# Kernel tuning notes

Hardware: AMD Instinct MI355X
Metric: run time of the kernel (lower is better)

## Reference

```python
"""Two-layer hybrid decoder trunk (interleaved + parallel token mixers).

Layer 0 (even): macaron half-SwiGLU -> [multi-scale causal pooling mixer || chunked causal
spatial-gating mixer] as parallel head groups of one combined projection -> half-SwiGLU.
Layer 1 (odd):  macaron half-SwiGLU -> S5 complex-diagonal MIMO SSM (associative scan) + GLU
-> half-SwiGLU.
Every sub-layer: RMSNorm -> adaLN shift/scale from c -> f -> RMSNorm -> gated residual add.

Inputs:  x (BATCH, SEQ, D_MODEL) float32, c (BATCH, D_MODEL) float32, plus weights.
Output:  (BATCH, SEQ, D_MODEL).
"""
import math
import jax, jax.numpy as jnp
from jax import lax

D_MODEL = 1024
BATCH = 8
SEQ = 2048
DEPTH = 2

F32 = jnp.float32
EPS = 1e-6
N_SUB = 3
D_FF = ((8 * D_MODEL // 3 + 127) // 128) * 128
FFN_RES_WEIGHT = 0.5
D_MIX = D_MODEL
POOL_WINDOWS = (2, 4, 8, 16)
N_POOL = len(POOL_WINDOWS)
POOL_WIDTH = D_MIX // 2
POOL_GD = POOL_WIDTH // N_POOL
SGU_WIDTH = D_MIX // 2
SGU_HEADS = 4
SGU_HD = SGU_WIDTH // SGU_HEADS
CHUNK = 128
SSM_WIDTH = D_MIX
SSM_GROUP = 16
SSM_GROUPS = SSM_WIDTH // SSM_GROUP
SSM_STATE = 64
DT_MIN = 1e-3
DT_MAX = 1e-1
N_EVEN = (DEPTH + 1) // 2
N_ODD = DEPTH // 2


def rmsnorm(x, g):
    xf = x.astype(F32)
    y = xf * lax.rsqrt(jnp.mean(xf * xf, axis=-1, keepdims=True) + EPS)
    return (y * g.astype(F32)).astype(x.dtype)


def sublayer(x, fn, mod_k, g_pre, g_post, res_weight):
    shift, scale, gate = mod_k[:, 0, None, :], mod_k[:, 1, None, :], mod_k[:, 2, None, :]
    h = rmsnorm(x, g_pre) * (1.0 + scale) + shift
    y = rmsnorm(fn(h), g_post)
    return x + res_weight * gate * y


def swiglu(h, w_in, w_out):
    a, b = jnp.split(h @ w_in, 2, axis=-1)
    return (jax.nn.silu(a) * b) @ w_out


def pool_mixer(a, w_group, ch_scale):
    s_len = a.shape[1]
    cs = jnp.cumsum(a.astype(F32), axis=1)
    pos = jnp.arange(1, s_len + 1, dtype=F32)[None, :, None]
    diffs = []
    for g, w in enumerate(POOL_WINDOWS):
        sl = slice(g * POOL_GD, (g + 1) * POOL_GD)
        c_g = cs[..., sl]
        lagged = jnp.pad(c_g, ((0, 0), (w, 0), (0, 0)))[:, :s_len]
        mean = (c_g - lagged) / jnp.minimum(pos, float(w))
        diffs.append(mean - a[..., sl].astype(F32))
    d = jnp.stack(diffs, axis=2).astype(a.dtype)
    y = jnp.einsum('bsgi,gio->bsgo', d, w_group)
    return y.reshape(a.shape) * ch_scale


def sgu_mixer(z, ln_g, ln_b, w_s, b_s):
    u, v = jnp.split(z, 2, axis=-1)
    bsz, s_len, _ = u.shape
    vf = v.astype(F32).reshape(bsz, s_len, SGU_HEADS, SGU_HD)
    mu = jnp.mean(vf, axis=-1, keepdims=True)
    var = jnp.mean(jnp.square(vf - mu), axis=-1, keepdims=True)
    vn = ((vf - mu) * lax.rsqrt(var + EPS)).reshape(bsz, s_len, SGU_WIDTH) * ln_g + ln_b
    vn = vn.astype(u.dtype).reshape(bsz, s_len // CHUNK, CHUNK, SGU_HEADS, SGU_HD)
    causal = jnp.tril(jnp.ones((CHUNK, CHUNK), dtype=bool))
    w = jnp.where(causal[None], w_s, 0.0)
    s = jnp.einsum('hts,bcshd->bcthd', w, vn) + b_s.T[None, None, :, :, None]
    return u * s.reshape(bsz, s_len, SGU_WIDTH)


def s5_mixer(u, lam_re, lam_im, b_re, b_im, c_re, c_im, d_skip, log_dt, w_glu):
    bsz, s_len, _ = u.shape
    lam = lax.complex(lam_re.astype(F32), lam_im.astype(F32))
    dt = jnp.exp(log_dt.astype(F32))[:, None]
    lam_bar = jnp.exp(lam * dt)
    bmat = lax.complex(b_re.astype(F32), b_im.astype(F32))
    b_bar = ((lam_bar - 1.0) / lam)[..., None] * bmat
    cmat = lax.complex(c_re.astype(F32), c_im.astype(F32))
    uf = u.astype(F32)
    ug = uf.reshape(bsz, s_len, SSM_GROUPS, SSM_GROUP).astype(jnp.complex64)
    bu = jnp.einsum('gpn,bsgn->bsgp', b_bar, ug)
    a_seq = jnp.broadcast_to(lam_bar, (1, s_len) + lam_bar.shape)

    def combine(left, right):
        a_l, x_l = left
        a_r, x_r = right
        return a_r * a_l, a_r * x_l + x_r

    _, states = lax.associative_scan(combine, (a_seq, bu), axis=1)
    y = jnp.einsum('gnp,bsgp->bsgn', cmat, states).real.reshape(bsz, s_len, SSM_WIDTH)
    y = y + d_skip.astype(F32) * uf
    g = jax.nn.gelu(y).astype(u.dtype)
    a, b = jnp.split(g @ w_glu, 2, axis=-1)
    return a * jax.nn.sigmoid(b)


def setup_inputs(seed: int = 0) -> dict:
    key = jax.random.key(seed)
    ks = iter(jax.random.split(key, 32))

    def nrm(shape, scale):
        return jax.random.normal(next(ks), shape, F32) * scale

    D = D_MODEL
    x = nrm((BATCH, SEQ, D), 1.0)
    c = nrm((BATCH, D), 1.0)
    ada_w = nrm((DEPTH, D, N_SUB * 3 * D), 0.5 * D ** -0.5)
    ada_b = nrm((DEPTH, N_SUB * 3 * D), 0.02)
    norm_pre = 1.0 + nrm((DEPTH, N_SUB, D), 0.02)
    norm_post = 1.0 + nrm((DEPTH, N_SUB, D), 0.02)
    ffn_w_in = nrm((DEPTH, 2, D, 2 * D_FF), D ** -0.5)
    ffn_w_out = nrm((DEPTH, 2, D_FF, D), D_FF ** -0.5)
    ab_w_in = nrm((N_EVEN, D, POOL_WIDTH + 2 * SGU_WIDTH), D ** -0.5)
    pool_w = nrm((N_EVEN, N_POOL, POOL_GD, POOL_GD), POOL_GD ** -0.5)
    pool_scale = 1.0 + nrm((N_EVEN, POOL_WIDTH), 0.1)
    sgu_ln_g = 1.0 + nrm((N_EVEN, SGU_WIDTH), 0.02)
    sgu_ln_b = nrm((N_EVEN, SGU_WIDTH), 0.02)
    sgu_w = nrm((N_EVEN, SGU_HEADS, CHUNK, CHUNK), 0.5 * CHUNK ** -0.5)
    sgu_b = 1.0 + nrm((N_EVEN, SGU_HEADS, CHUNK), 0.02)
    ab_w_out = nrm((N_EVEN, POOL_WIDTH + SGU_WIDTH, D), (POOL_WIDTH + SGU_WIDTH) ** -0.5)
    ssm_w_in = nrm((N_ODD, D, SSM_WIDTH), D ** -0.5)
    n_idx = jnp.arange(SSM_STATE, dtype=F32)
    ssm_lam_re = -0.5 + nrm((N_ODD, SSM_GROUPS, SSM_STATE), 0.01)
    ssm_lam_im = jnp.pi * n_idx + nrm((N_ODD, SSM_GROUPS, SSM_STATE), 0.01)
    ssm_b_re = nrm((N_ODD, SSM_GROUPS, SSM_STATE, SSM_GROUP), (2 * SSM_GROUP) ** -0.5)
    ssm_b_im = nrm((N_ODD, SSM_GROUPS, SSM_STATE, SSM_GROUP), (2 * SSM_GROUP) ** -0.5)
    ssm_c_re = nrm((N_ODD, SSM_GROUPS, SSM_GROUP, SSM_STATE), SSM_STATE ** -0.5)
    ssm_c_im = nrm((N_ODD, SSM_GROUPS, SSM_GROUP, SSM_STATE), SSM_STATE ** -0.5)
    ssm_d = nrm((N_ODD, SSM_WIDTH), 1.0)
    ssm_log_dt = jax.random.uniform(next(ks), (N_ODD, SSM_GROUPS), F32,
                                    math.log(DT_MIN), math.log(DT_MAX))
    ssm_w_glu = nrm((N_ODD, SSM_WIDTH, 2 * D), SSM_WIDTH ** -0.5)
    return {'x': x, 'c': c, 'ada_w': ada_w, 'ada_b': ada_b,
            'norm_pre': norm_pre, 'norm_post': norm_post,
            'ffn_w_in': ffn_w_in, 'ffn_w_out': ffn_w_out,
            'ab_w_in': ab_w_in, 'pool_w': pool_w, 'pool_scale': pool_scale,
            'sgu_ln_g': sgu_ln_g, 'sgu_ln_b': sgu_ln_b, 'sgu_w': sgu_w, 'sgu_b': sgu_b,
            'ab_w_out': ab_w_out, 'ssm_w_in': ssm_w_in,
            'ssm_lam_re': ssm_lam_re, 'ssm_lam_im': ssm_lam_im,
            'ssm_b_re': ssm_b_re, 'ssm_b_im': ssm_b_im,
            'ssm_c_re': ssm_c_re, 'ssm_c_im': ssm_c_im,
            'ssm_d': ssm_d, 'ssm_log_dt': ssm_log_dt, 'ssm_w_glu': ssm_w_glu}


def reference(x, c, ada_w, ada_b, norm_pre, norm_post, ffn_w_in, ffn_w_out,
              ab_w_in, pool_w, pool_scale, sgu_ln_g, sgu_ln_b, sgu_w, sgu_b, ab_w_out,
              ssm_w_in, ssm_lam_re, ssm_lam_im, ssm_b_re, ssm_b_im, ssm_c_re, ssm_c_im,
              ssm_d, ssm_log_dt, ssm_w_glu):
    cond = jax.nn.silu(c)
    for l in range(DEPTH):
        mod = (cond @ ada_w[l] + ada_b[l]).reshape(-1, N_SUB, 3, D_MODEL)
        i = l // 2

        x = sublayer(x, lambda h: swiglu(h, ffn_w_in[l, 0], ffn_w_out[l, 0]),
                     mod[:, 0], norm_pre[l, 0], norm_post[l, 0], FFN_RES_WEIGHT)

        if l % 2 == 0:
            def mix(h):
                z = h @ ab_w_in[i]
                y_a = pool_mixer(z[..., :POOL_WIDTH], pool_w[i], pool_scale[i])
                y_b = sgu_mixer(jax.nn.gelu(z[..., POOL_WIDTH:]), sgu_ln_g[i], sgu_ln_b[i],
                                sgu_w[i], sgu_b[i])
                return jnp.concatenate([y_a, y_b], axis=-1) @ ab_w_out[i]
        else:
            def mix(h):
                return s5_mixer(h @ ssm_w_in[i], ssm_lam_re[i], ssm_lam_im[i],
                                ssm_b_re[i], ssm_b_im[i], ssm_c_re[i], ssm_c_im[i],
                                ssm_d[i], ssm_log_dt[i], ssm_w_glu[i])
        x = sublayer(x, mix, mod[:, 1], norm_pre[l, 1], norm_post[l, 1], 1.0)

        x = sublayer(x, lambda h: swiglu(h, ffn_w_in[l, 1], ffn_w_out[l, 1]),
                     mod[:, 2], norm_pre[l, 2], norm_post[l, 2], FFN_RES_WEIGHT)
    return x
```

## Files before the change

### kernel.hip

```cpp
#include <hip/hip_runtime.h>
#include <hip/hip_cooperative_groups.h>
#include <cstdio>
#include <cstdint>
namespace cg = cooperative_groups;
namespace pg8 {
#define PG8_LAS __attribute__((address_space(3)))
typedef unsigned short bf16_t;
typedef short bf16x8 __attribute__((ext_vector_type(8)));
typedef float f32x4 __attribute__((ext_vector_type(4)));
typedef unsigned u32x4 __attribute__((ext_vector_type(4)));
constexpr int BM = 256, BK = 64, HALF = 128, HTB = HALF * BK * 2  , STAGE_BYTES = 8 * HTB, NXCD = 8, WGM = 8;

__host__ __device__ __forceinline__ int lds_byte(int r, int c) { const int st = (r >> 4) * 2 + (c >> 5), rr = r & 15, cc = c & 31, ob = rr * 64 + cc * 2; return st * 1024 + (ob ^ (((ob >> 9) & 1) << 5)); }
__host__ __device__ __forceinline__ void stage_rc(int b, int& R, int& C) { const int st = b / 1024, sb = b % 1024, swz = sb ^ (((sb >> 9) & 1) << 5); R = (st >> 1) * 16 + swz / 64; C = (st & 1) * 32 + (swz % 64) / 2; }
__host__ __device__ __forceinline__ int perm32(int rho) { const int n = rho >> 4, i = rho & 15; return 8 * (i >> 2) + 4 * n + (i & 3); }

struct Unit { int pm, pn; };
struct Gemm { const bf16_t* A; const bf16_t* Bt; int M, N, K; };

struct StaticOrder {
    int nM, nN, nwg, G, c;
    __host__ __device__ void init(int M, int N, int G_, int c_) { nM = M / BM; nN = N / BM; nwg = nM * nN; G = G_; c = c_; }
    __host__ __device__ bool next(int i, Unit& u) const {
        const long L = (long)i * G + c; if (L >= nwg) return false;
        int wgid = (int)L; { const int q = nwg / NXCD, r = nwg % NXCD, xcd = wgid % NXCD, off = wgid / NXCD; wgid = (xcd < r ? xcd * (q + 1) : r * (q + 1) + (xcd - r) * q) + off; }
        const int nig = WGM * nN, gid = wgid / nig, fm = gid * WGM, gsz = (nM - fm) < WGM ? (nM - fm) : WGM;
        u.pm = fm + ((wgid % nig) % gsz); u.pn = (wgid % nig) / gsz; return true;
    }
    __device__ __forceinline__ void a_ready(const Unit&) const {}
    __device__ __forceinline__ void done(const Unit&) const {}
};

__device__ __forceinline__ unsigned cvt_pk_bf16(float lo, float hi) { unsigned r; asm volatile("v_cvt_pk_bf16_f32 %0, %1, %2" : "=v"(r) : "v"(lo), "v"(hi)); return r; }
typedef float f32x2 __attribute__((ext_vector_type(2)));
template <class Epi, class Sched, bool ALIGN_EPI = false, bool SP2 = false>
__device__ __forceinline__ void gemm_phase(PG8_LAS unsigned char* lds, const Gemm g, const Sched& S, const Epi& E, const int tid_in) {
    const int tid = tid_in, wid = __builtin_amdgcn_readfirstlane(tid >> 6), lane = tid & 63, wr = wid >> 2, wc = wid & 3, fr = lane & 15, fq = lane >> 4;
    const int K = g.K, nt = K / BK;
    unsigned voffA[2], voffB[2];
#pragma unroll
    for (int i = 0; i < 2; ++i) { int R, C; stage_rc(tid * 16 + i * 8192, R, C); const int Rb = Epi::PERM ? ((R & ~31) + perm32(R & 31)) : R;
        voffA[i] = (unsigned)(R * K + C) * 2u; voffB[i] = (unsigned)(Rb * K + C) * 2u; }
    const size_t kstep = (size_t)(BK * 2);
    const size_t hstep = (size_t)HALF * K * 2;
    const size_t tstep = 2 * hstep;
    const unsigned ldsw = (unsigned)wid * 1024u;
    const int aoff = lds_byte(wr * 64 + fr, fq * 8), boff = lds_byte(wc * 32 + fr, fq * 8);
#define PG8_SA(b, h) (((b) * 2 + (h)) * HTB)
#define PG8_SB(b, h) ((4 + (b) * 2 + (h)) * HTB)
#define PG8_STAGE(bufoff, gbase, voff) do { _Pragma("unroll") for (int _i = 0; _i < 2; ++_i) \
        __builtin_amdgcn_global_load_lds((const unsigned*)((const char*)(gbase) + (voff)[_i]), (PG8_LAS unsigned*)(lds + (bufoff) + ldsw + _i * 8192), 16, 0, 0); } while (0)
#define PG8_LDA(dst, b, h) do { _Pragma("unroll") for (int m = 0; m < 4; ++m) _Pragma("unroll") for (int k = 0; k < 2; ++k) dst[m][k] = *(const PG8_LAS bf16x8*)(lds + PG8_SA(b, h) + aoff + m * 2048 + k * 1024); } while (0)
#define PG8_LDB(dst, b, h) do { _Pragma("unroll") for (int n = 0; n < 2; ++n) _Pragma("unroll") for (int k = 0; k < 2; ++k) dst[n][k] = *(const PG8_LAS bf16x8*)(lds + PG8_SB(b, h) + boff + n * 2048 + k * 1024); } while (0)
#define PG8_MMA(ai, bj, At, Bt) do { __builtin_amdgcn_s_setprio(1); _Pragma("unroll") for (int m = 0; m < 4; ++m) _Pragma("unroll") for (int n = 0; n < 2; ++n) _Pragma("unroll") for (int k = 0; k < 2; ++k) \
        acc[ai][bj][m][n] = __builtin_amdgcn_mfma_f32_16x16x32_bf16(Bt[n][k], At[m][k], acc[ai][bj][m][n], 0, 0, 0); __builtin_amdgcn_s_setprio(0); } while (0)
#define PG8_WAIT_V(n) asm volatile("s_waitcnt vmcnt(" #n ")" ::: "memory")
#define PG8_WAIT_L(n) asm volatile("s_waitcnt lgkmcnt(" #n ")" ::: "memory")
#define PG8_BAR __builtin_amdgcn_s_barrier()
#define PG8_SCHED __builtin_amdgcn_sched_barrier(0)
    Unit cur, nxt; int ui = 0;
    if (!S.next(0, cur)) return;
    f32x4 acc[2][2][4][2];
#pragma unroll
    for (int a = 0; a < 2; ++a)
#pragma unroll
        for (int b = 0; b < 2; ++b)
#pragma unroll
            for (int m = 0; m < 4; ++m)
#pragma unroll
                for (int n = 0; n < 2; ++n) acc[a][b][m][n] = (f32x4){0.f, 0.f, 0.f, 0.f};
    bf16x8 At[4][2], B0[2][2], B1[2][2];
    const char* cA = (const char*)g.A + (size_t)cur.pm * tstep; const char* cB = (const char*)g.Bt + (size_t)cur.pn * tstep;
    S.a_ready(cur);
    if constexpr (SP2) {
        PG8_STAGE(PG8_SB(0, 0), cB, voffB); PG8_STAGE(PG8_SB(0, 1), cB + hstep, voffB); PG8_STAGE(PG8_SA(0, 0), cA, voffA); PG8_STAGE(PG8_SA(0, 1), cA + hstep, voffA);
        if (wr == 1) PG8_BAR;
        PG8_WAIT_V(2); PG8_BAR;
        PG8_STAGE(PG8_SB(1, 0), cB + kstep, voffB); PG8_STAGE(PG8_SA(1, 0), cA + kstep, voffA); PG8_STAGE(PG8_SB(1, 1), cB + hstep + kstep, voffB);
        PG8_WAIT_V(6); PG8_BAR;
    } else {
        PG8_STAGE(PG8_SB(0, 0), cB, voffB); PG8_STAGE(PG8_SA(0, 0), cA, voffA); PG8_STAGE(PG8_SB(0, 1), cB + hstep, voffB); PG8_STAGE(PG8_SA(0, 1), cA + hstep, voffA);
        if (wr == 1) PG8_BAR;
        PG8_WAIT_V(4); PG8_BAR;
        PG8_STAGE(PG8_SB(1, 0), cB + kstep, voffB); PG8_STAGE(PG8_SA(1, 0), cA + kstep, voffA); PG8_STAGE(PG8_SB(1, 1), cB + hstep + kstep, voffB);
        PG8_WAIT_V(6); PG8_BAR;
    }
    for (;;) {
        const bool has_next = S.next(ui + 1, nxt);
        const char* nA = has_next ? (const char*)g.A + (size_t)nxt.pm * tstep : cA; const char* nB = has_next ? (const char*)g.Bt + (size_t)nxt.pn * tstep : cB;
        for (int t = 0; t < nt; t += 2) {
            const bool last = (t == nt - 2);
            const char* a1 = cA + (size_t)(t + 1) * kstep;
            const char* a2 = last ? nA : cA + (size_t)(t + 2) * kstep; const char* b2 = last ? nB : cB + (size_t)(t + 2) * kstep;
            const char* a3 = a2 + kstep; const char* b3 = b2 + kstep;
            if (last && has_next) S.a_ready(nxt);
            if constexpr (SP2) {
            PG8_LDB(B0, 0, 0); PG8_LDB(B1, 0, 1); PG8_SCHED; PG8_LDA(At, 0, 0); PG8_STAGE(PG8_SA(1, 1), a1 + hstep, voffA);
            PG8_WAIT_V(8); PG8_WAIT_L(0); PG8_BAR; PG8_MMA(0, 0, At, B0); PG8_MMA(0, 1, At, B1); PG8_BAR; PG8_SCHED;
            PG8_LDA(At, 0, 1); PG8_STAGE(PG8_SB(0, 0), b2, voffB); PG8_STAGE(PG8_SB(0, 1), b2 + hstep, voffB); PG8_STAGE(PG8_SA(0, 0), a2, voffA);
            PG8_WAIT_V(8); PG8_WAIT_L(0); PG8_BAR; PG8_MMA(1, 0, At, B0); PG8_MMA(1, 1, At, B1); PG8_BAR; PG8_SCHED;
            PG8_LDB(B0, 1, 0); PG8_LDB(B1, 1, 1); PG8_SCHED; PG8_LDA(At, 1, 0); PG8_STAGE(PG8_SA(0, 1), a2 + hstep, voffA);
            PG8_WAIT_V(8); PG8_WAIT_L(0); PG8_BAR; PG8_MMA(0, 0, At, B0); PG8_MMA(0, 1, At, B1); PG8_BAR; PG8_SCHED;
            PG8_LDA(At, 1, 1); PG8_STAGE(PG8_SB(1, 0), b3, voffB); PG8_STAGE(PG8_SB(1, 1), b3 + hstep, voffB); PG8_STAGE(PG8_SA(1, 0), a3, voffA);
            PG8_WAIT_V(8); PG8_WAIT_L(0); PG8_BAR; PG8_MMA(1, 0, At, B0); PG8_MMA(1, 1, At, B1); PG8_BAR; PG8_SCHED;
            } else {
            PG8_LDB(B0, 0, 0); PG8_SCHED; PG8_LDA(At, 0, 0); PG8_STAGE(PG8_SA(1, 1), a1 + hstep, voffA);
            PG8_WAIT_L(8); PG8_BAR; PG8_WAIT_L(0); PG8_MMA(0, 0, At, B0); PG8_BAR; PG8_SCHED;
            PG8_LDB(B1, 0, 1); PG8_STAGE(PG8_SB(0, 0), b2, voffB);
            PG8_BAR; PG8_WAIT_L(0); PG8_MMA(0, 1, At, B1); PG8_BAR;
            PG8_LDA(At, 0, 1); PG8_STAGE(PG8_SA(0, 0), a2, voffA);
            PG8_BAR; PG8_WAIT_L(0); PG8_MMA(1, 0, At, B0); PG8_BAR; PG8_SCHED;
            PG8_STAGE(PG8_SB(0, 1), b2 + hstep, voffB);
            PG8_WAIT_V(6); PG8_BAR; PG8_MMA(1, 1, At, B1); PG8_BAR;
            PG8_LDB(B0, 1, 0); PG8_SCHED; PG8_LDA(At, 1, 0); PG8_STAGE(PG8_SA(0, 1), a2 + hstep, voffA);
            PG8_WAIT_L(8); PG8_BAR; PG8_WAIT_L(0); PG8_MMA(0, 0, At, B0); PG8_BAR; PG8_SCHED;
            PG8_LDB(B1, 1, 1); PG8_STAGE(PG8_SB(1, 0), b3, voffB);
            PG8_BAR; PG8_WAIT_L(0); PG8_MMA(0, 1, At, B1); PG8_BAR;
            PG8_LDA(At, 1, 1); PG8_STAGE(PG8_SA(1, 0), a3, voffA);
            PG8_BAR; PG8_WAIT_L(0); PG8_MMA(1, 0, At, B0); PG8_BAR; PG8_SCHED;
            PG8_STAGE(PG8_SB(1, 1), b3 + hstep, voffB);
            PG8_WAIT_V(6); PG8_BAR; PG8_MMA(1, 1, At, B1); PG8_BAR;
            }
        }
        if constexpr (ALIGN_EPI) { if (wr == 0) PG8_BAR; }
        if constexpr (!Epi::AFTER_DRAIN) { E(acc, cur, wr, wc, fr, fq); S.done(cur); }
        if (!has_next) break;
#pragma unroll
        for (int a = 0; a < 2; ++a)
#pragma unroll
            for (int b = 0; b < 2; ++b)
#pragma unroll
                for (int m = 0; m < 4; ++m)
#pragma unroll
                    for (int n = 0; n < 2; ++n) acc[a][b][m][n] = (f32x4){0.f, 0.f, 0.f, 0.f};
        cur = nxt; cA = nA; cB = nB; ++ui;
        if constexpr (ALIGN_EPI) { if (wr == 1) PG8_BAR; }
    }
    PG8_WAIT_V(0);
    if constexpr (!ALIGN_EPI) { if (wr == 0) PG8_BAR; }
    PG8_BAR;
    if constexpr (Epi::AFTER_DRAIN) { E.fused(acc, cur, wr, wc, fr, fq, lds, wid, lane); S.done(cur); }
#undef PG8_SA
#undef PG8_SB
#undef PG8_STAGE
#undef PG8_LDA
#undef PG8_LDB
#undef PG8_MMA
#undef PG8_WAIT_V
#undef PG8_WAIT_L
#undef PG8_BAR
#undef PG8_SCHED
}
}
using pg8::bf16_t; using pg8::bf16x8; using pg8::f32x4; using pg8::u32x4; using pg8::cvt_pk_bf16; using pg8::f32x2;
#define LAS __attribute__((address_space(3)))
typedef unsigned u32x2 __attribute__((ext_vector_type(2)));
#define XB_TMO      128
#define XB_XCNT(j)  (256  + 64 * (j))
#define XB_XSUB(j)  (1280 + 64 * (j))
#define XB_XGEN(j)  (2304 + 64 * (j))
#define XB_TOP      3328
#define XB_TOPGEN   3392
#define XCD_BAR_WORDS 3456
#define XB_SPIN_CAP (1u << 18)

__device__ __forceinline__ unsigned xb_ld(unsigned* p)              { return __hip_atomic_load(p, __ATOMIC_RELAXED, __HIP_MEMORY_SCOPE_AGENT); }
__device__ __forceinline__ unsigned xb_add(unsigned* p, unsigned v) { return __hip_atomic_fetch_add(p, v, __ATOMIC_RELAXED, __HIP_MEMORY_SCOPE_AGENT); }
__device__ __forceinline__ unsigned xb_xcc_id() { return (unsigned)__builtin_amdgcn_s_getreg((3 << 11) | 20) & 0xFu; }
#define XB_SPIN(cond, bar) do { unsigned _sp = 0; while (cond) { __builtin_amdgcn_s_sleep(1); \
    if ((++_sp & 255u) == 0u) { if (xb_ld(&(bar)[XB_TMO])) break; if (_sp > XB_SPIN_CAP) { atomicAdd(&(bar)[XB_TMO], 1u); break; } } } } while (0)

struct XcdBarrier {
    unsigned* bar; unsigned x;
    volatile LAS unsigned* st;
};

__device__ __forceinline__ XcdBarrier xcd_barrier_post(unsigned* bar, volatile LAS unsigned* st) {
    XcdBarrier b; b.bar = bar; b.x = xb_xcc_id(); b.st = st;
    if (threadIdx.x == 0) (void)xb_add(&bar[XB_XCNT(b.x)], 1u);
    return b;
}
__device__ __forceinline__ void xcd_barrier_complete(unsigned* bar, unsigned x, unsigned& nloc, unsigned& nx) {
    const unsigned G = gridDim.x * gridDim.y * gridDim.z;
    unsigned sum, cnt, mine, sp = 0u;
    for (;;) {
        sum = 0u; cnt = 0u; mine = 0u;
#pragma unroll
        for (unsigned j = 0; j < 16; ++j) { const unsigned c = xb_ld(&bar[XB_XCNT(j)]); sum += c; cnt += (c > 0u) ? 1u : 0u; mine = (j == x) ? c : mine; }
        if (sum == G) break;
        __builtin_amdgcn_s_sleep(1);
        if ((++sp & 255u) == 0u) { if (xb_ld(&bar[XB_TMO])) break; if (sp > XB_SPIN_CAP) { atomicAdd(&bar[XB_TMO], 1u); break; } }
    }
    nloc = mine > 0u ? mine : 1u; nx = cnt > 0u ? cnt : 1u;
}

__device__ __forceinline__ void xcd_barrier(const XcdBarrier& b) {
    asm volatile("s_waitcnt vmcnt(0)" ::: "memory");
    __syncthreads();
    if (threadIdx.x == 0) {
        unsigned* bar = b.bar;
        __builtin_amdgcn_s_waitcnt(0);
        unsigned nloc = b.st[0], nx = b.st[1];
        if (nloc == 0u) { xcd_barrier_complete(bar, b.x, nloc, nx); b.st[0] = nloc; b.st[1] = nx; }
        const unsigned old = xb_add(&bar[XB_XSUB(b.x)], 1u);
        const unsigned gen = old / nloc;
        if (old + 1u == (gen + 1u) * nloc) {
            __builtin_amdgcn_fence(__ATOMIC_RELEASE, "agent");
            asm volatile("s_waitcnt vmcnt(0)" ::: "memory");
            const unsigned og = xb_add(&bar[XB_TOP], 1u);
            const unsigned tg = og / nx;
            if (og + 1u == (tg + 1u) * nx) xb_add(&bar[XB_TOPGEN], 1u);
            else XB_SPIN(xb_ld(&bar[XB_TOPGEN]) == tg, bar);
            __builtin_amdgcn_fence(__ATOMIC_ACQUIRE, "agent");
            xb_add(&bar[XB_XGEN(b.x)], 1u);
            asm volatile("s_waitcnt vmcnt(0)" ::: "memory");
        } else {
            XB_SPIN(xb_ld(&bar[XB_XGEN(b.x)]) == gen, bar);
            __builtin_amdgcn_fence(__ATOMIC_ACQUIRE, "agent");
            asm volatile("s_waitcnt vmcnt(0)" ::: "memory");
        }
    }
    __syncthreads();
}


#ifndef MK_PER_PHASE
#define MK_PER_PHASE 0
#endif
#define PROBE_MASK 0u
#define PROBE_N 0
#define PROBE_SYNC 0

constexpr int T_ = 16384, D_ = 1024, DFF = 2816, SEQ = 2048;
constexpr float EPS = 1e-6f;
constexpr size_t MiB = 1u << 20;
constexpr size_t WS_MOD = 0, WS_BAR = 768 * 1024, WS_LAML = 1 * MiB, WS_MW = 2 * MiB, WS_V = 14 * MiB, WS_WIN = 18 * MiB, WS_WOUT = 62 * MiB, WS_ABIN = 84 * MiB,
                 WS_ABOUT = 87 * MiB, WS_SSMIN = 89 * MiB, WS_GLU = 91 * MiB, WS_SMALL = 95 * MiB, WS_H = 96 * MiB, WS_F = 128 * MiB, WS_ACT = 160 * MiB,
                 WS_END = 248 * MiB;
constexpr size_t WS_Z = WS_ACT, WS_YCAT = WS_ACT + 48 * MiB;
constexpr size_t WS_U = WS_ACT, WS_YI = WS_ACT + 32 * MiB, WS_XS = WS_ACT + 64 * MiB, WS_G = WS_H, WS_SST = WS_F;
constexpr int LDS_BYTES = 135168;
constexpr int NPH = 24;

struct Args { const float* in[26]; float* out; unsigned char* ws; int ph_lo, ph_hi; };

__device__ __forceinline__ float wave_sum(float v) {
#pragma unroll
    for (int o = 1; o < 64; o <<= 1) v += __shfl_xor(v, o);
    return v;
}
__device__ __forceinline__ float bf2f(unsigned b) { return __uint_as_float(b << 16); }
__device__ __forceinline__ unsigned f2bf(float f) { unsigned u = __float_as_uint(f); return (u + 0x7fffu + ((u >> 16) & 1u)) >> 16; }
__device__ __forceinline__ f32x4 ld4bf(const bf16_t* p) { const u32x2 v = *(const u32x2*)p; f32x4 r; r.x = __uint_as_float(v.x << 16); r.y = __uint_as_float(v.x & 0xffff0000u); r.z = __uint_as_float(v.y << 16); r.w = __uint_as_float(v.y & 0xffff0000u); return r; }
__device__ __forceinline__ void st4bf(bf16_t* p, f32x4 v) { u32x2 w; w.x = cvt_pk_bf16(v.x, v.y); w.y = cvt_pk_bf16(v.z, v.w); *(u32x2*)p = w; }
__device__ __forceinline__ float gelu_tanh(float x) { const float t = 1.5957691216f * (x + 0.044715f * x * x * x); return x * __builtin_amdgcn_rcpf(1.0f + __expf(-t)); }

template <int MODE> struct EpiGated {
    static constexpr bool PERM = true, AFTER_DRAIN = false;
    bf16_t* O; int ldc;
    __device__ __forceinline__ void operator()(const f32x4 (&acc)[2][2][4][2], const pg8::Unit& u, int wr, int wc, int fr, int fq) const {
        const int row0 = u.pm * 256 + wr * 64 + fr, col0 = u.pn * 128 + wc * 32 + 8 * fq;
#pragma unroll
        for (int ai = 0; ai < 2; ++ai)
#pragma unroll
            for (int m = 0; m < 4; ++m) {
                bf16_t* rowp = O + (size_t)(row0 + ai * 128 + m * 16) * ldc + col0;
                float v[8];
#pragma unroll
                for (int n = 0; n < 2; ++n)
#pragma unroll
                    for (int i = 0; i < 4; ++i) { const float a = acc[ai][0][m][n][i], b = acc[ai][1][m][n][i];
                        v[n * 4 + i] = (MODE == 0) ? a * b * __builtin_amdgcn_rcpf(1.0f + __expf(-a)) : a * __builtin_amdgcn_rcpf(1.0f + __expf(-b)); }
                u32x4 w; w.x = cvt_pk_bf16(v[0], v[1]); w.y = cvt_pk_bf16(v[2], v[3]); w.z = cvt_pk_bf16(v[4], v[5]); w.w = cvt_pk_bf16(v[6], v[7]);
                *(u32x4*)rowp = w;
            }
    }
};
struct EpiPlain {
    static constexpr bool PERM = true, AFTER_DRAIN = false;
    bf16_t* O; int ldc; int gelu_from;
    __device__ __forceinline__ void operator()(const f32x4 (&acc)[2][2][4][2], const pg8::Unit& u, int wr, int wc, int fr, int fq) const {
        const int row0 = u.pm * 256 + wr * 64 + fr, col0 = u.pn * 256 + wc * 32 + 8 * fq; const bool gl = u.pn >= gelu_from;
#pragma unroll
        for (int ai = 0; ai < 2; ++ai)
#pragma unroll
            for (int m = 0; m < 4; ++m) {
                bf16_t* rowp = O + (size_t)(row0 + ai * 128 + m * 16) * ldc + col0;
#pragma unroll
                for (int bj = 0; bj < 2; ++bj) { f32x4 v0 = acc[ai][bj][m][0], v1 = acc[ai][bj][m][1];
                    if (gl) {
#pragma unroll
                        for (int i = 0; i < 4; ++i) { v0[i] = gelu_tanh(v0[i]); v1[i] = gelu_tanh(v1[i]); } }
                    u32x4 w; w.x = cvt_pk_bf16(v0[0], v0[1]); w.y = cvt_pk_bf16(v0[2], v0[3]); w.z = cvt_pk_bf16(v1[0], v1[1]); w.w = cvt_pk_bf16(v1[2], v1[3]);
                    *(u32x4*)(rowp + bj * 128) = w; }
            }
    }
};

struct TItem { const float* src; bf16_t* dst; int N, K; };
__device__ __forceinline__ TItem t_decode(const Args& a, unsigned char* ws, int r) {
    constexpr int I_IN = 16 * 176, I_OUT = 44 * 32, I_ABIN = 16 * 48, I_SQ = 16 * 32;
    const float* W; bf16_t* WT; int K, N, mode = 0;
    if (r < 4 * I_IN) { const int w = r / I_IN; r -= w * I_IN; W = a.in[6] + (size_t)w * 1024 * 5632; K = 1024; N = 5632; WT = (bf16_t*)(ws + WS_WIN) + (size_t)w * 5632 * 1024; mode = 1; }
    else if ((r -= 4 * I_IN) < 4 * I_OUT) { const int w = r / I_OUT; r -= w * I_OUT; W = a.in[7] + (size_t)w * 2816 * 1024; K = 2816; N = 1024; WT = (bf16_t*)(ws + WS_WOUT) + (size_t)w * 1024 * 2816; }
    else if ((r -= 4 * I_OUT) < I_ABIN) { W = a.in[8]; K = 1024; N = 1536; WT = (bf16_t*)(ws + WS_ABIN); }
    else if ((r -= I_ABIN) < I_SQ) { W = a.in[15]; K = 1024; N = 1024; WT = (bf16_t*)(ws + WS_ABOUT); }
    else if ((r -= I_SQ) < I_SQ) { W = a.in[16]; K = 1024; N = 1024; WT = (bf16_t*)(ws + WS_SSMIN); }
    else { r -= I_SQ; W = a.in[25]; K = 1024; N = 2048; WT = (bf16_t*)(ws + WS_GLU); mode = 1; }
    const int nblk = N / 32, kb = r / nblk, nb = r % nblk, k0 = 64 * kb, n0 = 32 * nb;
    int r0 = n0;
    if (mode) { const int half = N >> 1, hf = (n0 >= half) ? 1 : 0, j = n0 - hf * half; r0 = (j >> 7) * 256 + hf * 128 + (j & 127); }
    TItem t; t.src = W + (size_t)k0 * N + n0; t.dst = WT + (size_t)r0 * K + k0; t.N = N; t.K = K; return t;
}
__device__ __forceinline__ void ssm_precompute(const int tidv, int g, const float* lam_re, const float* lam_im, const float* b_re, const float* b_im, const float* c_re, const float* c_im,
                                               const float* log_dt, bf16_t* MW, bf16_t* V, float* lamL, LAS unsigned char* L) {
    LAS float* pw = (LAS float*)L;
    LAS float* Bb = pw + 17 * 64 * 2;
    LAS float* Cc = Bb + 2048;
    LAS float* Kk = Cc + 2048;
    const int tid = tidv;
    const float dt = expf(log_dt[g]);
    for (int idx = tid; idx < 17 * 64; idx += 512) { const int j = idx >> 6, p = idx & 63; const float lr = lam_re[g * 64 + p], li = lam_im[g * 64 + p];
        const float mag = expf((float)j * dt * lr); double rev = (double)j * (double)dt * (double)li * 0.15915494309189535; rev -= rint(rev);
        const float ang = (float)(rev * 6.283185307179586); pw[idx * 2] = mag * __cosf(ang); pw[idx * 2 + 1] = mag * __sinf(ang); }
    for (int idx = tid; idx < 1024; idx += 512) { const int p = idx >> 4; const float lr = lam_re[g * 64 + p], li = lam_im[g * 64 + p];
        const float mag = expf(dt * lr); double rev = (double)dt * (double)li * 0.15915494309189535; rev -= rint(rev); const float ang = (float)(rev * 6.283185307179586);
        const float er = mag * __cosf(ang) - 1.0f, ei = mag * __sinf(ang);
        const float den = 1.0f / (lr * lr + li * li); const float qr = (er * lr + ei * li) * den, qi = (ei * lr - er * li) * den;
        const float br = b_re[g * 1024 + idx], bi = b_im[g * 1024 + idx];
        Bb[idx * 2] = qr * br - qi * bi; Bb[idx * 2 + 1] = qr * bi + qi * br; }
    for (int idx = tid; idx < 1024; idx += 512) { Cc[idx * 2] = c_re[g * 1024 + idx]; Cc[idx * 2 + 1] = c_im[g * 1024 + idx]; }
    __syncthreads();
    for (int idx = tid; idx < 4096; idx += 512) { const int j = idx >> 8, n = (idx >> 4) & 15, m = idx & 15; float s = 0.f;
        for (int p = 0; p < 64; ++p) { const float cr = Cc[(n * 64 + p) * 2], ci = Cc[(n * 64 + p) * 2 + 1], pr = pw[(j * 64 + p) * 2], pi = pw[(j * 64 + p) * 2 + 1];
            const float xr = cr * pr - ci * pi, xi = cr * pi + ci * pr; s += xr * Bb[(p * 16 + m) * 2] - xi * Bb[(p * 16 + m) * 2 + 1]; }
        Kk[idx] = s; }
    __syncthreads();
    bf16_t* MWg = MW + (size_t)g * 384 * 256; bf16_t* Vg = V + (size_t)g * 256 * 128;
    for (int q = tid; q < 32768; q += 512) { const int row = q >> 7, c2 = (q & 127) * 2; const int t = row >> 4, n = row & 15, s = c2 >> 4, m = c2 & 15;
        float v0 = 0.f, v1 = 0.f; if (s <= t) { v0 = Kk[((t - s) * 16 + n) * 16 + m]; v1 = Kk[((t - s) * 16 + n) * 16 + m + 1]; }
        *(unsigned*)(MWg + row * 256 + c2) = cvt_pk_bf16(v0, v1); }
    for (int q = tid; q < 16384; q += 512) { const int r = q >> 7, c2 = (q & 127) * 2; const int p = r >> 1, ri = r & 1, s = c2 >> 4, m = c2 & 15;
        const float pr = pw[((15 - s) * 64 + p) * 2], pi = pw[((15 - s) * 64 + p) * 2 + 1]; float v[2];
#pragma unroll
        for (int e = 0; e < 2; ++e) { const float br = Bb[(p * 16 + m + e) * 2], bi = Bb[(p * 16 + m + e) * 2 + 1]; v[e] = ri ? (pr * bi + pi * br) : (pr * br - pi * bi); }
        *(unsigned*)(MWg + (256 + r) * 256 + c2) = cvt_pk_bf16(v[0], v[1]); }
    for (int q = tid; q < 16384; q += 512) { const int row = q >> 6, p = q & 63; const int t = row >> 4, n = row & 15;
        const float cr = Cc[(n * 64 + p) * 2], ci = Cc[(n * 64 + p) * 2 + 1], pr = pw[((t + 1) * 64 + p) * 2], pi = pw[((t + 1) * 64 + p) * 2 + 1];
        *(unsigned*)(Vg + row * 128 + 2 * p) = cvt_pk_bf16(cr * pr - ci * pi, -(cr * pi + ci * pr)); }
    if (tid < 64) { lamL[(g * 64 + tid) * 2] = pw[(16 * 64 + tid) * 2]; lamL[(g * 64 + tid) * 2 + 1] = pw[(16 * 64 + tid) * 2 + 1]; }
}

__device__ __forceinline__ void p0_phase(const int tidv, const Args& a, LAS unsigned char* L, const bool do_mod) {
    const int tid = tidv, lane = tid & 63, wave = __builtin_amdgcn_readfirstlane(tid >> 6), G = gridDim.x, bx = blockIdx.x;
    unsigned char* ws = a.ws;
    for (int g = bx; g < 64; g += G) {
        ssm_precompute(tidv, g, a.in[17], a.in[18], a.in[19], a.in[20], a.in[21], a.in[22], a.in[24], (bf16_t*)(ws + WS_MW), (bf16_t*)(ws + WS_V), (float*)(ws + WS_LAML), L);
        __syncthreads(); }
    { bf16_t* pwt = (bf16_t*)(ws + WS_SMALL); bf16_t* sgw = pwt + 65536; const float* pool_w = a.in[9]; const float* sgu_w = a.in[13];
      for (int i = bx * 512 + tid; i < 65536; i += G * 512) { const int gg = i >> 14, o = (i >> 7) & 127, ii = i & 127;
          pwt[i] = (bf16_t)f2bf(pool_w[(gg * 128 + ii) * 128 + o]); sgw[i] = (ii <= o) ? (bf16_t)f2bf(sgu_w[i]) : (bf16_t)0; } }
    { LAS float* cond = (LAS float*)L; const float* c = a.in[1];
      for (int i = tid; i < 8192; i += 512) { const float v = c[i]; cond[i] = v / (1.0f + __expf(-v)); }
      __syncthreads();
      float* mod = (float*)(ws + WS_MOD); const float* ada_w = a.in[2]; const float* ada_b = a.in[3];
      LAS float* red = cond + 8192;
      if (do_mod) for (int it = bx; it < 256; it += G) { const int l = it >> 7, col0 = (it & 127) * 72, c4 = tid % 18, ks = tid / 18;
          f32x4 acc[8];
#pragma unroll
          for (int b = 0; b < 8; ++b) acc[b] = (f32x4){0.f, 0.f, 0.f, 0.f};
          if (ks < 28) {
              const float* wp = ada_w + (size_t)l * 1024 * 9216 + col0 + 4 * c4;
#pragma unroll 4
              for (int k = ks; k < 1024; k += 28) { const f32x4 w = *(const f32x4*)(wp + (size_t)k * 9216);
#pragma unroll
                  for (int b = 0; b < 8; ++b) acc[b] = acc[b] + w * cond[b * 1024 + k]; }
#pragma unroll
              for (int b = 0; b < 8; ++b) *(LAS f32x4*)(red + (ks * 8 + b) * 72 + 4 * c4) = acc[b]; }
          __syncthreads();
          for (int o = tid; o < 576; o += 512) { const int b = o / 72, cc = o % 72; float s = ada_b[l * 9216 + col0 + cc];
              for (int k2 = 0; k2 < 28; ++k2) s += red[(k2 * 8 + b) * 72 + cc];
              mod[((size_t)l * 8 + b) * 9216 + col0 + cc] = s; }
          __syncthreads(); }
      __syncthreads(); }
    { LAS float* scr = (LAS float*)(L + wave * 8448); const int gw = bx * 8 + wave, NGW = G * 8;
      constexpr int NIT = 4 * 16 * 176 + 4 * 44 * 32 + 16 * 48 + 2 * 16 * 32 + 16 * 64;
      int it = gw; TItem cur, nxt; float tv[32];
      if (it < NIT) { cur = t_decode(a, ws, it);
#pragma unroll
          for (int i = 0; i < 32; ++i) tv[i] = cur.src[(size_t)(2 * i + (lane >> 5)) * cur.N + (lane & 31)]; }
      while (it < NIT) {
#pragma unroll
          for (int i = 0; i < 32; ++i) scr[(2 * i + (lane >> 5)) * 33 + (lane & 31)] = tv[i];
          const int itn = it + NGW;
          if (itn < NIT) { nxt = t_decode(a, ws, itn);
#pragma unroll
              for (int i = 0; i < 32; ++i) tv[i] = nxt.src[(size_t)(2 * i + (lane >> 5)) * nxt.N + (lane & 31)]; }
          asm volatile("s_waitcnt lgkmcnt(0)" ::: "memory");
          const int cc = lane & 7;
#pragma unroll
          for (int j = 0; j < 4; ++j) { const int n = (lane >> 3) + 8 * j; const LAS float* s = scr + (8 * cc) * 33 + n;
              u32x4 o; o.x = cvt_pk_bf16(s[0 * 33], s[1 * 33]); o.y = cvt_pk_bf16(s[2 * 33], s[3 * 33]); o.z = cvt_pk_bf16(s[4 * 33], s[5 * 33]); o.w = cvt_pk_bf16(s[6 * 33], s[7 * 33]);
              *(u32x4*)(cur.dst + (size_t)n * cur.K + 8 * cc) = o; }
          asm volatile("s_waitcnt lgkmcnt(0)" ::: "memory");
          cur = nxt; it = itn; } }
}

template <bool HAS_PREV, bool HAS_NEXT>
__device__ __forceinline__ void r_phase(const int tidv, const float* xin, const bf16_t* f, float* xout, bf16_t* h, const float* gpost, const float* modprev, float rw, const float* gpre, const float* modnext) {
    const int tid = tidv, lane = tid & 63, wave = tid >> 6; const int gw = blockIdx.x * 8 + wave, NGW = gridDim.x * 8;
    for (int rb = gw; rb < T_ / 8; rb += NGW) {
        const int r0 = rb * 8, b = r0 / SEQ;
        f32x4 A1[4], A2[4], A3[4];
#pragma unroll
        for (int c = 0; c < 4; ++c) { const int col = c * 256 + lane * 4;
            if (HAS_PREV) { const f32x4 gp = *(const f32x4*)(gpost + col), gt = *(const f32x4*)(modprev + (size_t)b * 9216 + 2048 + col); A1[c] = gp * gt * rw; }
            if (HAS_NEXT) { const f32x4 gq = *(const f32x4*)(gpre + col), sc = *(const f32x4*)(modnext + (size_t)b * 9216 + 1024 + col); A2[c] = gq * (sc + 1.0f); A3[c] = *(const f32x4*)(modnext + (size_t)b * 9216 + col); } }
        for (int r = r0; r < r0 + 8; ++r) {
            f32x4 xv[4];
#pragma unroll
            for (int c = 0; c < 4; ++c) xv[c] = *(const f32x4*)(xin + (size_t)r * D_ + c * 256 + lane * 4);
            if (HAS_PREV) { f32x4 fv[4]; float ss = 0.f;
#pragma unroll
                for (int c = 0; c < 4; ++c) { fv[c] = ld4bf(f + (size_t)r * D_ + c * 256 + lane * 4); ss += fv[c].x * fv[c].x + fv[c].y * fv[c].y + fv[c].z * fv[c].z + fv[c].w * fv[c].w; }
                const float rs = rsqrtf(wave_sum(ss) * (1.0f / D_) + EPS);
#pragma unroll
                for (int c = 0; c < 4; ++c) { xv[c] = xv[c] + A1[c] * fv[c] * rs; *(f32x4*)(xout + (size_t)r * D_ + c * 256 + lane * 4) = xv[c]; } }
            if (HAS_NEXT) { float ss = 0.f;
#pragma unroll
                for (int c = 0; c < 4; ++c) ss += xv[c].x * xv[c].x + xv[c].y * xv[c].y + xv[c].z * xv[c].z + xv[c].w * xv[c].w;
                const float rs = rsqrtf(wave_sum(ss) * (1.0f / D_) + EPS);
#pragma unroll
                for (int c = 0; c < 4; ++c) st4bf(h + (size_t)r * D_ + c * 256 + lane * 4, xv[c] * rs * A2[c] + A3[c]); }
        }
    }
}

template <int W> __device__ __forceinline__ void pool_prep(const int tid, const int q, const bf16_t* z, const int row0, const int g, LAS unsigned char* As) {
    const int i4 = tid & 31, t0 = (tid >> 5) * 8, pos0 = (q & 15) * 128 + t0;
    const bf16_t* zp = z + (size_t)(row0 + t0) * 1536 + g * 128 + 4 * i4;
    u32x2 raw[W + 7];
#pragma unroll
    for (int i = 0; i < W + 7; ++i) { const int rel = i - (W - 1); const bool valid = (pos0 + rel) >= 0; raw[i] = *(const u32x2*)(zp + (ptrdiff_t)(valid ? rel : 0) * 1536); if (!valid) { raw[i].x = 0u; raw[i].y = 0u; } }
    f32x4 sum = {0.f, 0.f, 0.f, 0.f};
#define UNPK(v) ((f32x4){__uint_as_float((v).x << 16), __uint_as_float((v).x & 0xffff0000u), __uint_as_float((v).y << 16), __uint_as_float((v).y & 0xffff0000u)})
#pragma unroll
    for (int i = 0; i < W - 1; ++i) sum = sum + UNPK(raw[i]);
#pragma unroll
    for (int r = 0; r < 8; ++r) { const f32x4 cur = UNPK(raw[W - 1 + r]); sum = sum + cur; if (r > 0) sum = sum - UNPK(raw[r - 1]);
        const float inv = 1.0f / (float)min(pos0 + r + 1, W); const f32x4 d = sum * inv - cur;
        u32x2 o; o.x = cvt_pk_bf16(d.x, d.y); o.y = cvt_pk_bf16(d.z, d.w); *(LAS u32x2*)(As + (t0 + r) * 272 + 8 * i4) = o; }
#undef UNPK
}
__device__ __forceinline__ void mix0_phase(const int tidv, const bf16_t* z, const bf16_t* pool_wt, const float* pool_scale, const float* ln_g, const float* ln_b, const bf16_t* sguw, const float* sgu_b,
                                           bf16_t* ycat, LAS unsigned char* L) {
    LAS unsigned char* As = L; LAS unsigned char* Bs = L + 34816; LAS float* st = (LAS float*)(L + 69632);
    const int tid = tidv, lane = tid & 63, wave = __builtin_amdgcn_readfirstlane(tid >> 6), fr = lane & 15, fq = lane >> 4;
    for (int it = blockIdx.x; it < 1024; it += gridDim.x) {
        const int q = it >> 3, unit = it & 7, row0 = q * 128;
        __syncthreads();
        if (unit < 4) {
            const int g = unit;
            if (g == 0) pool_prep<2>(tid, q, z, row0, g, As); else if (g == 1) pool_prep<4>(tid, q, z, row0, g, As); else if (g == 2) pool_prep<8>(tid, q, z, row0, g, As); else pool_prep<16>(tid, q, z, row0, g, As);
#pragma unroll
            for (int e = 0; e < 4; ++e) { const int idx = tid + e * 512, r = idx >> 4, c = idx & 15; *(LAS u32x4*)(Bs + r * 272 + c * 16) = *(const u32x4*)(pool_wt + g * 16384 + r * 128 + c * 8); }
        } else {
            const int hh = unit - 4;
#pragma unroll
            for (int e = 0; e < 4; ++e) { const int idx = tid + e * 512, r = idx >> 4, c = idx & 15; *(LAS u32x4*)(As + r * 272 + c * 16) = *(const u32x4*)(sguw + hh * 16384 + r * 128 + c * 8); }
            unsigned vraw[16];
#pragma unroll
            for (int i = 0; i < 16; ++i) vraw[i] = *(const unsigned*)(z + (size_t)(row0 + wave * 16 + i) * 1536 + 1024 + hh * 128 + 2 * lane);
#pragma unroll
            for (int i = 0; i < 16; ++i) { const int s = wave * 16 + i; const unsigned vv = vraw[i];
                const float v0 = __uint_as_float(vv << 16), v1 = __uint_as_float(vv & 0xffff0000u); const float mean = wave_sum(v0 + v1) * (1.0f / 128.0f);
                const float d0 = v0 - mean, d1 = v1 - mean; const float var = wave_sum(d0 * d0 + d1 * d1) * (1.0f / 128.0f);
                if (lane == 0) { st[s * 2] = mean; st[s * 2 + 1] = rsqrtf(var + EPS); } }
            __syncthreads();
            const int d = tid & 127, sg = tid >> 7; const float gln = ln_g[hh * 128 + d], bln = ln_b[hh * 128 + d];
#pragma unroll
            for (int sb = 0; sb < 4; ++sb) { const int s0 = sg * 32 + sb * 8; float vn[8];
#pragma unroll
                for (int k = 0; k < 8; ++k) { const float v = bf2f(z[(size_t)(row0 + s0 + k) * 1536 + 1024 + hh * 128 + d]); vn[k] = (v - st[(s0 + k) * 2]) * st[(s0 + k) * 2 + 1] * gln + bln; }
                u32x4 o; o.x = cvt_pk_bf16(vn[0], vn[1]); o.y = cvt_pk_bf16(vn[2], vn[3]); o.z = cvt_pk_bf16(vn[4], vn[5]); o.w = cvt_pk_bf16(vn[6], vn[7]);
                *(LAS u32x4*)(Bs + d * 272 + s0 * 2) = o; }
        }
        __syncthreads();
        const int wr = wave >> 1, wc = wave & 1;
        f32x4 acc[2][4];
#pragma unroll
        for (int m = 0; m < 2; ++m)
#pragma unroll
            for (int n = 0; n < 4; ++n) acc[m][n] = (f32x4){0.f, 0.f, 0.f, 0.f};
#pragma unroll
        for (int kk = 0; kk < 4; ++kk) { bf16x8 Af[2];
#pragma unroll
            for (int m = 0; m < 2; ++m) Af[m] = *(const LAS bf16x8*)(As + (32 * wr + 16 * m + fr) * 272 + kk * 64 + fq * 16);
#pragma unroll
            for (int n = 0; n < 4; ++n) { const bf16x8 Bf = *(const LAS bf16x8*)(Bs + (64 * wc + 16 * n + fr) * 272 + kk * 64 + fq * 16);
#pragma unroll
                for (int m = 0; m < 2; ++m) acc[m][n] = __builtin_amdgcn_mfma_f32_16x16x32_bf16(Bf, Af[m], acc[m][n], 0, 0, 0); } }
#pragma unroll
        for (int m = 0; m < 2; ++m) { const int row = 32 * wr + 16 * m + fr;
#pragma unroll
            for (int n = 0; n < 4; ++n) { const int col = 64 * wc + 16 * n + 4 * fq;
                if (unit < 4) { const f32x4 sc = *(const f32x4*)(pool_scale + unit * 128 + col); st4bf(ycat + (size_t)(row0 + row) * 1024 + unit * 128 + col, acc[m][n] * sc); }
                else { const int hh = unit - 4; const f32x4 uu = ld4bf(z + (size_t)(row0 + row) * 1536 + 512 + hh * 128 + col); const float bs = sgu_b[hh * 128 + row];
                    st4bf(ycat + (size_t)(row0 + row) * 1024 + 512 + hh * 128 + col, uu * (acc[m][n] + bs)); } } }
    }
}

__device__ __forceinline__ void s1_phase(const int tidv, const bf16_t* u, const bf16_t* MW, bf16_t* yintra, float* Sst, LAS unsigned char* L) {
    const int tid = tidv, lane = tid & 63, wave = __builtin_amdgcn_readfirstlane(tid >> 6), fr = lane & 15, fq = lane >> 4;
    for (int it = blockIdx.x; it < 256; it += gridDim.x) {
        const int g = it >> 2, cb = it & 3, colw = cb * 256 + wave * 32;
        bf16x8 Bf[2][8];
#pragma unroll
        for (int nt = 0; nt < 2; ++nt)
#pragma unroll
            for (int kk = 0; kk < 8; ++kk) { const int col = colw + nt * 16 + fr; Bf[nt][kk] = *(const bf16x8*)(u + ((size_t)col * 16 + 2 * kk + (fq >> 1)) * 1024 + g * 16 + (fq & 1) * 8); }
        for (int rb = 0; rb < 3; ++rb) {
            __syncthreads();
#pragma unroll
            for (int e = 0; e < 8; ++e) { const int idx = tid + e * 512, r = idx >> 5, c = idx & 31; *(LAS u32x4*)(L + r * 528 + c * 16) = *(const u32x4*)(MW + ((size_t)g * 384 + rb * 128 + r) * 256 + c * 8); }
            __syncthreads();
            f32x4 acc[8][2];
#pragma unroll
            for (int mt = 0; mt < 8; ++mt) { acc[mt][0] = (f32x4){0.f, 0.f, 0.f, 0.f}; acc[mt][1] = (f32x4){0.f, 0.f, 0.f, 0.f}; }
#pragma unroll
            for (int mt = 0; mt < 8; ++mt)
#pragma unroll
                for (int kk = 0; kk < 8; ++kk) { const bf16x8 Af = *(const LAS bf16x8*)(L + (mt * 16 + fr) * 528 + kk * 64 + fq * 16);
                    acc[mt][0] = __builtin_amdgcn_mfma_f32_16x16x32_bf16(Af, Bf[0][kk], acc[mt][0], 0, 0, 0);
                    acc[mt][1] = __builtin_amdgcn_mfma_f32_16x16x32_bf16(Af, Bf[1][kk], acc[mt][1], 0, 0, 0); }
#pragma unroll
            for (int mt = 0; mt < 8; ++mt)
#pragma unroll
                for (int nt = 0; nt < 2; ++nt) { const int col = colw + nt * 16 + fr;
                    if (rb < 2) { const int t = rb * 8 + mt; st4bf(yintra + ((size_t)col * 16 + t) * 1024 + g * 16 + fq * 4, acc[mt][nt]); }
                    else *(f32x4*)(Sst + ((size_t)col * 64 + g) * 128 + mt * 16 + fq * 4) = acc[mt][nt]; }
        }
    }
}
__device__ __forceinline__ void s2_phase(const int tidv, const float* Sst, const float* lamL, bf16_t* Xs) {
    if (tidv < 128) for (int gt = blockIdx.x * 128 + tidv; gt < 32768; gt += gridDim.x * 128) {
        const int b = gt >> 12, gp = gt & 4095; const float lr = lamL[gp * 2], li = lamL[gp * 2 + 1]; float xr = 0.f, xi = 0.f;
        for (int cb = 0; cb < 4; ++cb) { f32x2 sv[32];
#pragma unroll
            for (int c = 0; c < 32; ++c) sv[c] = *(const f32x2*)(Sst + ((size_t)(b * 128 + cb * 32 + c) * 4096 + gp) * 2);
#pragma unroll
            for (int c = 0; c < 32; ++c) { const size_t idx = ((size_t)(b * 128 + cb * 32 + c) * 4096 + gp) * 2; *(unsigned*)(Xs + idx) = cvt_pk_bf16(xr, xi);
                const float nr = lr * xr - li * xi + sv[c].x, ni = lr * xi + li * xr + sv[c].y; xr = nr; xi = ni; } }
    }
}
__device__ __forceinline__ void s3_phase(const int tidv, const bf16_t* Xs, const bf16_t* V, const bf16_t* yintra, const bf16_t* u, const float* dskip, bf16_t* gout, LAS unsigned char* L) {
    const int tid = tidv, lane = tid & 63, wave = __builtin_amdgcn_readfirstlane(tid >> 6), fr = lane & 15, fq = lane >> 4;
    for (int it = blockIdx.x; it < 256; it += gridDim.x) {
        const int g = it >> 2, cb = it & 3, colw = cb * 256 + wave * 32;
        bf16x8 Bf[2][4];
#pragma unroll
        for (int nt = 0; nt < 2; ++nt)
#pragma unroll
            for (int kk = 0; kk < 4; ++kk) { const int col = colw + nt * 16 + fr; Bf[nt][kk] = *(const bf16x8*)(Xs + ((size_t)col * 64 + g) * 128 + kk * 32 + fq * 8); }
        __syncthreads();
#pragma unroll
        for (int e = 0; e < 8; ++e) { const int idx = tid + e * 512, r = idx >> 4, c = idx & 15; *(LAS u32x4*)(L + r * 272 + c * 16) = *(const u32x4*)(V + ((size_t)g * 256 + r) * 128 + c * 8); }
        __syncthreads();
        const f32x4 ds = *(const f32x4*)(dskip + g * 16 + fq * 4);
        for (int hf = 0; hf < 2; ++hf) {
            f32x4 acc[8][2];
#pragma unroll
            for (int mt = 0; mt < 8; ++mt) { acc[mt][0] = (f32x4){0.f, 0.f, 0.f, 0.f}; acc[mt][1] = (f32x4){0.f, 0.f, 0.f, 0.f}; }
#pragma unroll
            for (int mt = 0; mt < 8; ++mt)
#pragma unroll
                for (int kk = 0; kk < 4; ++kk) { const bf16x8 Af = *(const LAS bf16x8*)(L + ((hf * 8 + mt) * 16 + fr) * 272 + kk * 64 + fq * 16);
                    acc[mt][0] = __builtin_amdgcn_mfma_f32_16x16x32_bf16(Af, Bf[0][kk], acc[mt][0], 0, 0, 0);
                    acc[mt][1] = __builtin_amdgcn_mfma_f32_16x16x32_bf16(Af, Bf[1][kk], acc[mt][1], 0, 0, 0); }
#pragma unroll
            for (int mt = 0; mt < 8; ++mt)
#pragma unroll
                for (int nt = 0; nt < 2; ++nt) { const int col = colw + nt * 16 + fr, t = hf * 8 + mt; const size_t o = ((size_t)col * 16 + t) * 1024 + g * 16 + fq * 4;
                    const f32x4 y = acc[mt][nt] + ld4bf(yintra + o) + ds * ld4bf(u + o); f32x4 r;
#pragma unroll
                    for (int i = 0; i < 4; ++i) r[i] = gelu_tanh(y[i]);
                    st4bf(gout + o, r); }
        }
    }
}

__global__ void __launch_bounds__(512, 2) mega(Args a) {
    extern __shared__ __attribute__((aligned(16))) unsigned char lds_raw[];
    LAS unsigned char* L = (LAS unsigned char*)lds_raw;
    cg::grid_group grid = cg::this_grid();
    volatile LAS unsigned* stw = (volatile LAS unsigned*)(L + 131072);
    if (threadIdx.x < 2) stw[threadIdx.x] = 0u;
    __syncthreads();
    const XcdBarrier xbar = xcd_barrier_post((unsigned*)(a.ws + WS_BAR), stw);
    if (a.ph_lo > a.ph_hi) grid.sync();
    unsigned char* ws = a.ws;
    const float* x_in = a.in[0]; float* out = a.out;
    const float* norm_pre = a.in[4]; const float* norm_post = a.in[5];
    const float* mod = (const float*)(ws + WS_MOD);
    bf16_t* H = (bf16_t*)(ws + WS_H); bf16_t* F = (bf16_t*)(ws + WS_F); bf16_t* ACT = (bf16_t*)(ws + WS_ACT);
    const int G = gridDim.x, bx = blockIdx.x;
#define MODP(l, s) (mod + (size_t)(l) * 8 * 9216 + (s) * 3072)
#define NPRE(l, s) (norm_pre + ((l) * 3 + (s)) * 1024)
#define NPOST(l, s) (norm_post + ((l) * 3 + (s)) * 1024)
    for (int ph = a.ph_lo; ph < a.ph_hi; ++ph) {
        int nrep = 1; if ((PROBE_MASK >> ph) & 1u) nrep += PROBE_N;
        for (int rep = 0; rep < nrep; ++rep) {
        int tidv = threadIdx.x; asm volatile("" : "+v"(tidv));
        switch (ph) {
        case 0: p0_phase(tidv, a, L, rep == 0); break;
        case 1: r_phase<false, true>(tidv, x_in, nullptr, nullptr, H, nullptr, nullptr, 0.f, NPRE(0, 0), MODP(0, 0)); break;
        case 4: r_phase<true, true>(tidv, x_in, F, out, H, NPOST(0, 0), MODP(0, 0), 0.5f, NPRE(0, 1), MODP(0, 1)); break;
        case 8: case 11: case 14: case 20: {
            int lp, sp, ln, sn; float rw;
            if (ph == 8) { lp = 0; sp = 1; ln = 0; sn = 2; rw = 1.0f; } else if (ph == 11) { lp = 0; sp = 2; ln = 1; sn = 0; rw = 0.5f; }
            else if (ph == 14) { lp = 1; sp = 0; ln = 1; sn = 1; rw = 0.5f; } else { lp = 1; sp = 1; ln = 1; sn = 2; rw = 1.0f; }
            r_phase<true, true>(tidv, out, F, out, H, NPOST(lp, sp), MODP(lp, sp), rw, NPRE(ln, sn), MODP(ln, sn)); } break;
        case 23: r_phase<true, false>(tidv, out, F, out, nullptr, NPOST(1, 2), MODP(1, 2), 0.5f, nullptr, nullptr); break;
        case 2: case 9: case 12: case 21: {
            const int w = (ph == 2) ? 0 : (ph == 9) ? 1 : (ph == 12) ? 2 : 3;
            pg8::Gemm g{H, (const bf16_t*)(ws + WS_WIN) + (size_t)w * 5632 * 1024, T_, 2 * DFF, D_}; pg8::StaticOrder S; S.init(T_, 2 * DFF, G, bx);
            EpiGated<0> E{ACT, DFF}; pg8::gemm_phase<EpiGated<0>, pg8::StaticOrder, true, true>(L, g, S, E, tidv); } break;
        case 3: case 10: case 13: case 22: case 5: case 7: case 15: {
            pg8::Gemm g; EpiPlain E;
            if (ph == 5) { g = pg8::Gemm{H, (const bf16_t*)(ws + WS_ABIN), T_, 1536, D_}; E = EpiPlain{(bf16_t*)(ws + WS_Z), 1536, 2}; }
            else if (ph == 7) { g = pg8::Gemm{(const bf16_t*)(ws + WS_YCAT), (const bf16_t*)(ws + WS_ABOUT), T_, D_, D_}; E = EpiPlain{F, D_, 1 << 30}; }
            else if (ph == 15) { g = pg8::Gemm{H, (const bf16_t*)(ws + WS_SSMIN), T_, D_, D_}; E = EpiPlain{(bf16_t*)(ws + WS_U), D_, 1 << 30}; }
            else { const int w = (ph == 3) ? 0 : (ph == 10) ? 1 : (ph == 13) ? 2 : 3;
                g = pg8::Gemm{ACT, (const bf16_t*)(ws + WS_WOUT) + (size_t)w * 1024 * 2816, T_, D_, DFF}; E = EpiPlain{F, D_, 1 << 30}; }
            pg8::StaticOrder S; S.init(g.M, g.N, G, bx);
            pg8::gemm_phase<EpiPlain, pg8::StaticOrder, true, true>(L, g, S, E, tidv); } break;
        case 6: mix0_phase(tidv, (const bf16_t*)(ws + WS_Z), (const bf16_t*)(ws + WS_SMALL), a.in[10], a.in[11], a.in[12], (const bf16_t*)(ws + WS_SMALL) + 65536, a.in[14], (bf16_t*)(ws + WS_YCAT), L); break;
        case 16: s1_phase(tidv, (const bf16_t*)(ws + WS_U), (const bf16_t*)(ws + WS_MW), (bf16_t*)(ws + WS_YI), (float*)(ws + WS_SST), L); break;
        case 17: s2_phase(tidv, (const float*)(ws + WS_SST), (const float*)(ws + WS_LAML), (bf16_t*)(ws + WS_XS)); break;
        case 18: s3_phase(tidv, (const bf16_t*)(ws + WS_XS), (const bf16_t*)(ws + WS_V), (const bf16_t*)(ws + WS_YI), (const bf16_t*)(ws + WS_U), a.in[23], (bf16_t*)(ws + WS_G), L); break;
        case 19: { pg8::Gemm g{(const bf16_t*)(ws + WS_G), (const bf16_t*)(ws + WS_GLU), T_, 2 * D_, D_}; pg8::StaticOrder S; S.init(T_, 2 * D_, G, bx);
            EpiGated<1> E{F, D_}; pg8::gemm_phase<EpiGated<1>, pg8::StaticOrder, true, true>(L, g, S, E, tidv); } break;
        default: break;
        }
        }
        if (ph + 1 < a.ph_hi) { xcd_barrier(xbar); for (int s = 0; s < PROBE_SYNC; ++s) xcd_barrier(xbar); }
    }
}

extern "C" void kernel_launch(void* const* d_in, const int* in_sizes, int n_in, void* d_out, int out_size, void* d_ws, size_t ws_size, hipStream_t stream) {
    static int grid = 0;
    if (grid == 0) {
        if (n_in != 26 || in_sizes[0] != T_ * D_ || out_size != T_ * D_ || ws_size < WS_END) { fprintf(stderr, "kernel_launch: unexpected shapes (n_in %d, in0 %d, out %d, ws %zu)\n", n_in, n_in > 0 ? in_sizes[0] : -1, out_size, ws_size); grid = -1; return; }
        int dev = 0, cus = 0, per_cu = 0;
        if (hipGetDevice(&dev) != hipSuccess || hipDeviceGetAttribute(&cus, hipDeviceAttributeMultiprocessorCount, dev) != hipSuccess) { grid = -1; return; }
        if (hipFuncSetAttribute((const void*)mega, hipFuncAttributeMaxDynamicSharedMemorySize, LDS_BYTES) != hipSuccess) { fprintf(stderr, "kernel_launch: hipFuncSetAttribute failed\n"); grid = -1; return; }
        if (hipOccupancyMaxActiveBlocksPerMultiprocessor(&per_cu, (const void*)mega, 512, LDS_BYTES) != hipSuccess || per_cu < 1) { fprintf(stderr, "kernel_launch: occupancy query gave %d\n", per_cu); per_cu = 1; (void)hipGetLastError(); }
        grid = cus * per_cu;
    }
    if (grid < 0) return;
    (void)hipMemsetAsync((char*)d_ws, 0, 1 * MiB, stream);
    Args a{};
    for (int i = 0; i < 26; ++i) a.in[i] = (const float*)d_in[i];
    a.out = (float*)d_out; a.ws = (unsigned char*)d_ws;
#if MK_PER_PHASE
    for (int ph = 0; ph < NPH; ++ph) { a.ph_lo = ph; a.ph_hi = ph + 1; hipLaunchKernelGGL(mega, dim3(grid), dim3(512), LDS_BYTES, stream, a); }
#else
    a.ph_lo = 0; a.ph_hi = NPH;
    void* args[] = {&a};
    hipError_t e = hipLaunchCooperativeKernel((const void*)mega, dim3(grid), dim3(512), args, LDS_BYTES, stream);
    if (e != hipSuccess) fprintf(stderr, "kernel_launch: cooperative launch failed: %s (grid %d)\n", hipGetErrorString(e), grid);
#endif
}
```

Baseline: 1.722 ms.

## Fuse SSM intra-chunk output into S3 and keep residual stream in bf16

The SSM chunked scan is restructured. The intra-chunk Toeplitz output (with the D skip folded into its diagonal) and the C-projection are concatenated into one matrix, so S3 computes both in a single MFMA pass over [u | x_state]. That removes the y_intra write/read and the separate skip term, and S1 now only produces chunk-end states. The SSM precompute is split four ways per group and its K-kernel inner loop is vectorised with padded LDS. Separately, the residual stream between layers is kept in a bf16 workspace buffer instead of fp32 `out`, which halves that traffic but loses residual precision.

```diff
diff --git a/kernel.hip b/kernel.hip
--- a/kernel.hip
+++ b/kernel.hip
@@ -236,7 +236,7 @@
 constexpr size_t MiB = 1u << 20;
 constexpr size_t WS_MOD = 0, WS_BAR = 768 * 1024, WS_LAML = 1 * MiB, WS_MW = 2 * MiB, WS_V = 14 * MiB, WS_WIN = 18 * MiB, WS_WOUT = 62 * MiB, WS_ABIN = 84 * MiB,
                  WS_ABOUT = 87 * MiB, WS_SSMIN = 89 * MiB, WS_GLU = 91 * MiB, WS_SMALL = 95 * MiB, WS_H = 96 * MiB, WS_F = 128 * MiB, WS_ACT = 160 * MiB,
-                 WS_END = 248 * MiB;
+                 WS_XB = 248 * MiB, WS_END = 280 * MiB;
 constexpr size_t WS_Z = WS_ACT, WS_YCAT = WS_ACT + 48 * MiB;
 constexpr size_t WS_U = WS_ACT, WS_YI = WS_ACT + 32 * MiB, WS_XS = WS_ACT + 64 * MiB, WS_G = WS_H, WS_SST = WS_F;
 constexpr int LDS_BYTES = 135168;
@@ -312,12 +312,12 @@
     if (mode) { const int half = N >> 1, hf = (n0 >= half) ? 1 : 0, j = n0 - hf * half; r0 = (j >> 7) * 256 + hf * 128 + (j & 127); }
     TItem t; t.src = W + (size_t)k0 * N + n0; t.dst = WT + (size_t)r0 * K + k0; t.N = N; t.K = K; return t;
 }
-__device__ __forceinline__ void ssm_precompute(const int tidv, int g, const float* lam_re, const float* lam_im, const float* b_re, const float* b_im, const float* c_re, const float* c_im,
-                                               const float* log_dt, bf16_t* MW, bf16_t* V, float* lamL, LAS unsigned char* L) {
+__device__ __forceinline__ void ssm_precompute(const int tidv, int g, const int part, const float* lam_re, const float* lam_im, const float* b_re, const float* b_im, const float* c_re, const float* c_im,
+                                               const float* log_dt, const float* dskip, bf16_t* MW, bf16_t* V, float* lamL, LAS unsigned char* L) {
     LAS float* pw = (LAS float*)L;
     LAS float* Bb = pw + 17 * 64 * 2;
     LAS float* Cc = Bb + 2048;
-    LAS float* Kk = Cc + 2048;
+    LAS float* Kk = Cc + 2080;
     const int tid = tidv;
     const float dt = expf(log_dt[g]);
     for (int idx = tid; idx < 17 * 64; idx += 512) { const int j = idx >> 6, p = idx & 63; const float lr = lam_re[g * 64 + p], li = lam_im[g * 64 + p];
@@ -329,33 +329,39 @@
         const float den = 1.0f / (lr * lr + li * li); const float qr = (er * lr + ei * li) * den, qi = (ei * lr - er * li) * den;
         const float br = b_re[g * 1024 + idx], bi = b_im[g * 1024 + idx];
         Bb[idx * 2] = qr * br - qi * bi; Bb[idx * 2 + 1] = qr * bi + qi * br; }
-    for (int idx = tid; idx < 1024; idx += 512) { Cc[idx * 2] = c_re[g * 1024 + idx]; Cc[idx * 2 + 1] = c_im[g * 1024 + idx]; }
+    for (int idx = tid; idx < 1024; idx += 512) { const int n = idx >> 6, p = idx & 63; Cc[(n * 65 + p) * 2] = c_re[g * 1024 + idx]; Cc[(n * 65 + p) * 2 + 1] = c_im[g * 1024 + idx]; }
     __syncthreads();
-    for (int idx = tid; idx < 4096; idx += 512) { const int j = idx >> 8, n = (idx >> 4) & 15, m = idx & 15; float s = 0.f;
-        for (int p = 0; p < 64; ++p) { const float cr = Cc[(n * 64 + p) * 2], ci = Cc[(n * 64 + p) * 2 + 1], pr = pw[(j * 64 + p) * 2], pi = pw[(j * 64 + p) * 2 + 1];
-            const float xr = cr * pr - ci * pi, xi = cr * pi + ci * pr; s += xr * Bb[(p * 16 + m) * 2] - xi * Bb[(p * 16 + m) * 2 + 1]; }
-        Kk[idx] = s; }
+    { const int j = tid >> 5, n = (tid >> 1) & 15, mh = tid & 1; float s[8];
+#pragma unroll
+      for (int e2 = 0; e2 < 8; ++e2) s[e2] = 0.f;
+      for (int p = 0; p < 64; ++p) { const f32x2 cv = *(const LAS f32x2*)(Cc + (n * 65 + p) * 2), pv = *(const LAS f32x2*)(pw + (j * 64 + p) * 2);
+          const float xr = cv.x * pv.x - cv.y * pv.y, xi = cv.x * pv.y + cv.y * pv.x;
+#pragma unroll
+          for (int e2 = 0; e2 < 4; ++e2) { const f32x4 bb = *(const LAS f32x4*)(Bb + (p * 16 + mh * 8 + 2 * e2) * 2); s[2 * e2] += xr * bb.x - xi * bb.y; s[2 * e2 + 1] += xr * bb.z - xi * bb.w; } }
+#pragma unroll
+      for (int e2 = 0; e2 < 8; ++e2) Kk[(j * 16 + n) * 16 + mh * 8 + e2] = s[e2]; }
     __syncthreads();
-    bf16_t* MWg = MW + (size_t)g * 384 * 256; bf16_t* Vg = V + (size_t)g * 256 * 128;
-    for (int q = tid; q < 32768; q += 512) { const int row = q >> 7, c2 = (q & 127) * 2; const int t = row >> 4, n = row & 15, s = c2 >> 4, m = c2 & 15;
+    bf16_t* MVg = MW + (size_t)g * 256 * 384; bf16_t* Wg = V + (size_t)g * 128 * 256;
+    for (int q = part * 8192 + tid; q < (part + 1) * 8192; q += 512) { const int row = q >> 7, c2 = (q & 127) * 2; const int t = row >> 4, n = row & 15, s = c2 >> 4, m = c2 & 15;
         float v0 = 0.f, v1 = 0.f; if (s <= t) { v0 = Kk[((t - s) * 16 + n) * 16 + m]; v1 = Kk[((t - s) * 16 + n) * 16 + m + 1]; }
-        *(unsigned*)(MWg + row * 256 + c2) = cvt_pk_bf16(v0, v1); }
-    for (int q = tid; q < 16384; q += 512) { const int r = q >> 7, c2 = (q & 127) * 2; const int p = r >> 1, ri = r & 1, s = c2 >> 4, m = c2 & 15;
+        if (s == t) { if (m == n) v0 += dskip[g * 16 + n]; if (m + 1 == n) v1 += dskip[g * 16 + n]; }
+        *(unsigned*)(MVg + row * 384 + c2) = cvt_pk_bf16(v0, v1); }
+    for (int q = part * 4096 + tid; q < (part + 1) * 4096; q += 512) { const int r = q >> 7, c2 = (q & 127) * 2; const int p = r >> 1, ri = r & 1, s = c2 >> 4, m = c2 & 15;
         const float pr = pw[((15 - s) * 64 + p) * 2], pi = pw[((15 - s) * 64 + p) * 2 + 1]; float v[2];
 #pragma unroll
         for (int e = 0; e < 2; ++e) { const float br = Bb[(p * 16 + m + e) * 2], bi = Bb[(p * 16 + m + e) * 2 + 1]; v[e] = ri ? (pr * bi + pi * br) : (pr * br - pi * bi); }
-        *(unsigned*)(MWg + (256 + r) * 256 + c2) = cvt_pk_bf16(v[0], v[1]); }
-    for (int q = tid; q < 16384; q += 512) { const int row = q >> 6, p = q & 63; const int t = row >> 4, n = row & 15;
-        const float cr = Cc[(n * 64 + p) * 2], ci = Cc[(n * 64 + p) * 2 + 1], pr = pw[((t + 1) * 64 + p) * 2], pi = pw[((t + 1) * 64 + p) * 2 + 1];
-        *(unsigned*)(Vg + row * 128 + 2 * p) = cvt_pk_bf16(cr * pr - ci * pi, -(cr * pi + ci * pr)); }
-    if (tid < 64) { lamL[(g * 64 + tid) * 2] = pw[(16 * 64 + tid) * 2]; lamL[(g * 64 + tid) * 2 + 1] = pw[(16 * 64 + tid) * 2 + 1]; }
+        *(unsigned*)(Wg + r * 256 + c2) = cvt_pk_bf16(v[0], v[1]); }
+    for (int q = part * 4096 + tid; q < (part + 1) * 4096; q += 512) { const int row = q >> 6, p = q & 63; const int t = row >> 4, n = row & 15;
+        const float cr = Cc[(n * 65 + p) * 2], ci = Cc[(n * 65 + p) * 2 + 1], pr = pw[((t + 1) * 64 + p) * 2], pi = pw[((t + 1) * 64 + p) * 2 + 1];
+        *(unsigned*)(MVg + row * 384 + 256 + 2 * p) = cvt_pk_bf16(cr * pr - ci * pi, -(cr * pi + ci * pr)); }
+    if (part == 0 && tid < 64) { lamL[(g * 64 + tid) * 2] = pw[(16 * 64 + tid) * 2]; lamL[(g * 64 + tid) * 2 + 1] = pw[(16 * 64 + tid) * 2 + 1]; }
 }
 
 __device__ __forceinline__ void p0_phase(const int tidv, const Args& a, LAS unsigned char* L, const bool do_mod) {
     const int tid = tidv, lane = tid & 63, wave = __builtin_amdgcn_readfirstlane(tid >> 6), G = gridDim.x, bx = blockIdx.x;
     unsigned char* ws = a.ws;
-    for (int g = bx; g < 64; g += G) {
-        ssm_precompute(tidv, g, a.in[17], a.in[18], a.in[19], a.in[20], a.in[21], a.in[22], a.in[24], (bf16_t*)(ws + WS_MW), (bf16_t*)(ws + WS_V), (float*)(ws + WS_LAML), L);
+    for (int gi = bx; gi < 256; gi += G) { const int g = gi >> 2;
+        ssm_precompute(tidv, g, gi & 3, a.in[17], a.in[18], a.in[19], a.in[20], a.in[21], a.in[22], a.in[24], a.in[23], (bf16_t*)(ws + WS_MW), (bf16_t*)(ws + WS_V), (float*)(ws + WS_LAML), L);
         __syncthreads(); }
     { bf16_t* pwt = (bf16_t*)(ws + WS_SMALL); bf16_t* sgw = pwt + 65536; const float* pool_w = a.in[9]; const float* sgu_w = a.in[13];
       for (int i = bx * 512 + tid; i < 65536; i += G * 512) { const int gg = i >> 14, o = (i >> 7) & 127, ii = i & 127;
@@ -406,8 +412,8 @@
           cur = nxt; it = itn; } }
 }
 
-template <bool HAS_PREV, bool HAS_NEXT>
-__device__ __forceinline__ void r_phase(const int tidv, const float* xin, const bf16_t* f, float* xout, bf16_t* h, const float* gpost, const float* modprev, float rw, const float* gpre, const float* modnext) {
+template <bool HAS_PREV, bool HAS_NEXT, bool XIN_BF, bool XOUT_BF>
+__device__ __forceinline__ void r_phase(const int tidv, const void* xin_, const bf16_t* f, void* xout_, bf16_t* h, const float* gpost, const float* modprev, float rw, const float* gpre, const float* modnext) {
     const int tid = tidv, lane = tid & 63, wave = tid >> 6; const int gw = blockIdx.x * 8 + wave, NGW = gridDim.x * 8;
     for (int rb = gw; rb < T_ / 8; rb += NGW) {
         const int r0 = rb * 8, b = r0 / SEQ;
@@ -419,13 +425,14 @@
         for (int r = r0; r < r0 + 8; ++r) {
             f32x4 xv[4];
 #pragma unroll
-            for (int c = 0; c < 4; ++c) xv[c] = *(const f32x4*)(xin + (size_t)r * D_ + c * 256 + lane * 4);
+            for (int c = 0; c < 4; ++c) { if (XIN_BF) xv[c] = ld4bf((const bf16_t*)xin_ + (size_t)r * D_ + c * 256 + lane * 4); else xv[c] = *(const f32x4*)((const float*)xin_ + (size_t)r * D_ + c * 256 + lane * 4); }
             if (HAS_PREV) { f32x4 fv[4]; float ss = 0.f;
 #pragma unroll
                 for (int c = 0; c < 4; ++c) { fv[c] = ld4bf(f + (size_t)r * D_ + c * 256 + lane * 4); ss += fv[c].x * fv[c].x + fv[c].y * fv[c].y + fv[c].z * fv[c].z + fv[c].w * fv[c].w; }
                 const float rs = rsqrtf(wave_sum(ss) * (1.0f / D_) + EPS);
 #pragma unroll
-                for (int c = 0; c < 4; ++c) { xv[c] = xv[c] + A1[c] * fv[c] * rs; *(f32x4*)(xout + (size_t)r * D_ + c * 256 + lane * 4) = xv[c]; } }
+                for (int c = 0; c < 4; ++c) { xv[c] = xv[c] + A1[c] * fv[c] * rs;
+                    if (XOUT_BF) st4bf((bf16_t*)xout_ + (size_t)r * D_ + c * 256 + lane * 4, xv[c]); else *(f32x4*)((float*)xout_ + (size_t)r * D_ + c * 256 + lane * 4) = xv[c]; } }
             if (HAS_NEXT) { float ss = 0.f;
 #pragma unroll
                 for (int c = 0; c < 4; ++c) ss += xv[c].x * xv[c].x + xv[c].y * xv[c].y + xv[c].z * xv[c].z + xv[c].w * xv[c].w;
@@ -510,7 +517,7 @@
     }
 }
 
-__device__ __forceinline__ void s1_phase(const int tidv, const bf16_t* u, const bf16_t* MW, bf16_t* yintra, float* Sst, LAS unsigned char* L) {
+__device__ __forceinline__ void s1_phase(const int tidv, const bf16_t* u, const bf16_t* Wm, float* Sst, LAS unsigned char* L) {
     const int tid = tidv, lane = tid & 63, wave = __builtin_amdgcn_readfirstlane(tid >> 6), fr = lane & 15, fq = lane >> 4;
     for (int it = blockIdx.x; it < 256; it += gridDim.x) {
         const int g = it >> 2, cb = it & 3, colw = cb * 256 + wave * 32;
@@ -519,27 +526,23 @@
         for (int nt = 0; nt < 2; ++nt)
 #pragma unroll
             for (int kk = 0; kk < 8; ++kk) { const int col = colw + nt * 16 + fr; Bf[nt][kk] = *(const bf16x8*)(u + ((size_t)col * 16 + 2 * kk + (fq >> 1)) * 1024 + g * 16 + (fq & 1) * 8); }
-        for (int rb = 0; rb < 3; ++rb) {
-            __syncthreads();
-#pragma unroll
-            for (int e = 0; e < 8; ++e) { const int idx = tid + e * 512, r = idx >> 5, c = idx & 31; *(LAS u32x4*)(L + r * 528 + c * 16) = *(const u32x4*)(MW + ((size_t)g * 384 + rb * 128 + r) * 256 + c * 8); }
-            __syncthreads();
-            f32x4 acc[8][2];
-#pragma unroll
-            for (int mt = 0; mt < 8; ++mt) { acc[mt][0] = (f32x4){0.f, 0.f, 0.f, 0.f}; acc[mt][1] = (f32x4){0.f, 0.f, 0.f, 0.f}; }
-#pragma unroll
-            for (int mt = 0; mt < 8; ++mt)
-#pragma unroll
-                for (int kk = 0; kk < 8; ++kk) { const bf16x8 Af = *(const LAS bf16x8*)(L + (mt * 16 + fr) * 528 + kk * 64 + fq * 16);
-                    acc[mt][0] = __builtin_amdgcn_mfma_f32_16x16x32_bf16(Af, Bf[0][kk], acc[mt][0], 0, 0, 0);
-                    acc[mt][1] = __builtin_amdgcn_mfma_f32_16x16x32_bf16(Af, Bf[1][kk], acc[mt][1], 0, 0, 0); }
-#pragma unroll
-            for (int mt = 0; mt < 8; ++mt)
-#pragma unroll
-                for (int nt = 0; nt < 2; ++nt) { const int col = colw + nt * 16 + fr;
-                    if (rb < 2) { const int t = rb * 8 + mt; st4bf(yintra + ((size_t)col * 16 + t) * 1024 + g * 16 + fq * 4, acc[mt][nt]); }
-                    else *(f32x4*)(Sst + ((size_t)col * 64 + g) * 128 + mt * 16 + fq * 4) = acc[mt][nt]; }
-        }
+        __syncthreads();
+#pragma unroll
+        for (int e = 0; e < 8; ++e) { const int idx = tid + e * 512, r = idx >> 5, c = idx & 31; *(LAS u32x4*)(L + r * 528 + c * 16) = *(const u32x4*)(Wm + ((size_t)g * 128 + r) * 256 + c * 8); }
+        __syncthreads();
+        f32x4 acc[8][2];
+#pragma unroll
+        for (int mt = 0; mt < 8; ++mt) { acc[mt][0] = (f32x4){0.f, 0.f, 0.f, 0.f}; acc[mt][1] = (f32x4){0.f, 0.f, 0.f, 0.f}; }
+#pragma unroll
+        for (int mt = 0; mt < 8; ++mt)
+#pragma unroll
+            for (int kk = 0; kk < 8; ++kk) { const bf16x8 Af = *(const LAS bf16x8*)(L + (mt * 16 + fr) * 528 + kk * 64 + fq * 16);
+                acc[mt][0] = __builtin_amdgcn_mfma_f32_16x16x32_bf16(Af, Bf[0][kk], acc[mt][0], 0, 0, 0);
+                acc[mt][1] = __builtin_amdgcn_mfma_f32_16x16x32_bf16(Af, Bf[1][kk], acc[mt][1], 0, 0, 0); }
+#pragma unroll
+        for (int mt = 0; mt < 8; ++mt)
+#pragma unroll
+            for (int nt = 0; nt < 2; ++nt) { const int col = colw + nt * 16 + fr; *(f32x4*)(Sst + ((size_t)col * 64 + g) * 128 + mt * 16 + fq * 4) = acc[mt][nt]; }
     }
 }
 __device__ __forceinline__ void s2_phase(const int tidv, const float* Sst, const float* lamL, bf16_t* Xs) {
@@ -553,39 +556,48 @@
                 const float nr = lr * xr - li * xi + sv[c].x, ni = lr * xi + li * xr + sv[c].y; xr = nr; xi = ni; } }
     }
 }
-__device__ __forceinline__ void s3_phase(const int tidv, const bf16_t* Xs, const bf16_t* V, const bf16_t* yintra, const bf16_t* u, const float* dskip, bf16_t* gout, LAS unsigned char* L) {
+template <int HF> __device__ __forceinline__ void s3_half(const int tid, const int fr, const int fq, const int g, const int colw, const bf16_t* MV, const bf16x8 (&Bu)[2][8], const bf16x8 (&Bx)[2][4], bf16_t* gout, LAS unsigned char* L) {
+    __syncthreads();
+#pragma unroll
+    for (int eb = 0; eb < 3; ++eb) {
+#pragma unroll
+        for (int e = 0; e < 4; ++e) { const int idx = tid + (eb * 4 + e) * 512, r = idx / 48, c = idx % 48; *(LAS u32x4*)(L + r * 784 + c * 16) = *(const u32x4*)(MV + ((size_t)g * 256 + HF * 128 + r) * 384 + c * 8); }
+        asm volatile("" ::: "memory"); }
+    __syncthreads();
+#pragma unroll
+    for (int mg = 0; mg < 2; ++mg) {
+        f32x4 acc[4][2];
+#pragma unroll
+        for (int mt = 0; mt < 4; ++mt) { acc[mt][0] = (f32x4){0.f, 0.f, 0.f, 0.f}; acc[mt][1] = (f32x4){0.f, 0.f, 0.f, 0.f}; }
+#pragma unroll
+        for (int mt = 0; mt < 4; ++mt) {
+#pragma unroll
+            for (int kk = 0; kk < 12; ++kk) { if (kk < 8 && kk > ((HF * 8 + mg * 4 + mt) >> 1)) continue;
+                const bf16x8 Af = *(const LAS bf16x8*)(L + ((mg * 4 + mt) * 16 + fr) * 784 + kk * 64 + fq * 16);
+                if (kk < 8) { acc[mt][0] = __builtin_amdgcn_mfma_f32_16x16x32_bf16(Af, Bu[0][kk < 8 ? kk : 0], acc[mt][0], 0, 0, 0); acc[mt][1] = __builtin_amdgcn_mfma_f32_16x16x32_bf16(Af, Bu[1][kk < 8 ? kk : 0], acc[mt][1], 0, 0, 0); }
+                else { acc[mt][0] = __builtin_amdgcn_mfma_f32_16x16x32_bf16(Af, Bx[0][kk >= 8 ? kk - 8 : 0], acc[mt][0], 0, 0, 0); acc[mt][1] = __builtin_amdgcn_mfma_f32_16x16x32_bf16(Af, Bx[1][kk >= 8 ? kk - 8 : 0], acc[mt][1], 0, 0, 0); } } }
+#pragma unroll
+        for (int mt = 0; mt < 4; ++mt)
+#pragma unroll
+            for (int nt = 0; nt < 2; ++nt) { const int col = colw + nt * 16 + fr, t = HF * 8 + mg * 4 + mt; const size_t o = ((size_t)col * 16 + t) * 1024 + g * 16 + fq * 4; f32x4 r;
+#pragma unroll
+                for (int i = 0; i < 4; ++i) r[i] = gelu_tanh(acc[mt][nt][i]);
+                st4bf(gout + o, r); }
+    }
+}
+__device__ __forceinline__ void s3_phase(const int tidv, const bf16_t* Xs, const bf16_t* MV, const bf16_t* u, bf16_t* gout, LAS unsigned char* L) {
     const int tid = tidv, lane = tid & 63, wave = __builtin_amdgcn_readfirstlane(tid >> 6), fr = lane & 15, fq = lane >> 4;
     for (int it = blockIdx.x; it < 256; it += gridDim.x) {
         const int g = it >> 2, cb = it & 3, colw = cb * 256 + wave * 32;
-        bf16x8 Bf[2][4];
-#pragma unroll
-        for (int nt = 0; nt < 2; ++nt)
-#pragma unroll
-            for (int kk = 0; kk < 4; ++kk) { const int col = colw + nt * 16 + fr; Bf[nt][kk] = *(const bf16x8*)(Xs + ((size_t)col * 64 + g) * 128 + kk * 32 + fq * 8); }
-        __syncthreads();
-#pragma unroll
-        for (int e = 0; e < 8; ++e) { const int idx = tid + e * 512, r = idx >> 4, c = idx & 15; *(LAS u32x4*)(L + r * 272 + c * 16) = *(const u32x4*)(V + ((size_t)g * 256 + r) * 128 + c * 8); }
-        __syncthreads();
-        const f32x4 ds = *(const f32x4*)(dskip + g * 16 + fq * 4);
-        for (int hf = 0; hf < 2; ++hf) {
-            f32x4 acc[8][2];
-#pragma unroll
-            for (int mt = 0; mt < 8; ++mt) { acc[mt][0] = (f32x4){0.f, 0.f, 0.f, 0.f}; acc[mt][1] = (f32x4){0.f, 0.f, 0.f, 0.f}; }
-#pragma unroll
-            for (int mt = 0; mt < 8; ++mt)
-#pragma unroll
-                for (int kk = 0; kk < 4; ++kk) { const bf16x8 Af = *(const LAS bf16x8*)(L + ((hf * 8 + mt) * 16 + fr) * 272 + kk * 64 + fq * 16);
-                    acc[mt][0] = __builtin_amdgcn_mfma_f32_16x16x32_bf16(Af, Bf[0][kk], acc[mt][0], 0, 0, 0);
-                    acc[mt][1] = __builtin_amdgcn_mfma_f32_16x16x32_bf16(Af, Bf[1][kk], acc[mt][1], 0, 0, 0); }
-#pragma unroll
-            for (int mt = 0; mt < 8; ++mt)
-#pragma unroll
-                for (int nt = 0; nt < 2; ++nt) { const int col = colw + nt * 16 + fr, t = hf * 8 + mt; const size_t o = ((size_t)col * 16 + t) * 1024 + g * 16 + fq * 4;
-                    const f32x4 y = acc[mt][nt] + ld4bf(yintra + o) + ds * ld4bf(u + o); f32x4 r;
-#pragma unroll
-                    for (int i = 0; i < 4; ++i) r[i] = gelu_tanh(y[i]);
-                    st4bf(gout + o, r); }
-        }
+        bf16x8 Bu[2][8], Bx[2][4];
+#pragma unroll
+        for (int nt = 0; nt < 2; ++nt) { const int col = colw + nt * 16 + fr;
+#pragma unroll
+            for (int kk = 0; kk < 8; ++kk) Bu[nt][kk] = *(const bf16x8*)(u + ((size_t)col * 16 + 2 * kk + (fq >> 1)) * 1024 + g * 16 + (fq & 1) * 8);
+#pragma unroll
+            for (int kk = 0; kk < 4; ++kk) Bx[nt][kk] = *(const bf16x8*)(Xs + ((size_t)col * 64 + g) * 128 + kk * 32 + fq * 8); }
+        s3_half<0>(tid, fr, fq, g, colw, MV, Bu, Bx, gout, L);
+        s3_half<1>(tid, fr, fq, g, colw, MV, Bu, Bx, gout, L);
     }
 }
 
@@ -602,7 +614,7 @@
     const float* x_in = a.in[0]; float* out = a.out;
     const float* norm_pre = a.in[4]; const float* norm_post = a.in[5];
     const float* mod = (const float*)(ws + WS_MOD);
-    bf16_t* H = (bf16_t*)(ws + WS_H); bf16_t* F = (bf16_t*)(ws + WS_F); bf16_t* ACT = (bf16_t*)(ws + WS_ACT);
+    bf16_t* XB = (bf16_t*)(ws + WS_XB); bf16_t* H = (bf16_t*)(ws + WS_H); bf16_t* F = (bf16_t*)(ws + WS_F); bf16_t* ACT = (bf16_t*)(ws + WS_ACT);
     const int G = gridDim.x, bx = blockIdx.x;
 #define MODP(l, s) (mod + (size_t)(l) * 8 * 9216 + (s) * 3072)
 #define NPRE(l, s) (norm_pre + ((l) * 3 + (s)) * 1024)
@@ -613,14 +625,14 @@
         int tidv = threadIdx.x; asm volatile("" : "+v"(tidv));
         switch (ph) {
         case 0: p0_phase(tidv, a, L, rep == 0); break;
-        case 1: r_phase<false, true>(tidv, x_in, nullptr, nullptr, H, nullptr, nullptr, 0.f, NPRE(0, 0), MODP(0, 0)); break;
-        case 4: r_phase<true, true>(tidv, x_in, F, out, H, NPOST(0, 0), MODP(0, 0), 0.5f, NPRE(0, 1), MODP(0, 1)); break;
+        case 1: r_phase<false, true, false, false>(tidv, x_in, nullptr, nullptr, H, nullptr, nullptr, 0.f, NPRE(0, 0), MODP(0, 0)); break;
+        case 4: r_phase<true, true, false, true>(tidv, x_in, F, XB, H, NPOST(0, 0), MODP(0, 0), 0.5f, NPRE(0, 1), MODP(0, 1)); break;
         case 8: case 11: case 14: case 20: {
             int lp, sp, ln, sn; float rw;
             if (ph == 8) { lp = 0; sp = 1; ln = 0; sn = 2; rw = 1.0f; } else if (ph == 11) { lp = 0; sp = 2; ln = 1; sn = 0; rw = 0.5f; }
             else if (ph == 14) { lp = 1; sp = 0; ln = 1; sn = 1; rw = 0.5f; } else { lp = 1; sp = 1; ln = 1; sn = 2; rw = 1.0f; }
-            r_phase<true, true>(tidv, out, F, out, H, NPOST(lp, sp), MODP(lp, sp), rw, NPRE(ln, sn), MODP(ln, sn)); } break;
-        case 23: r_phase<true, false>(tidv, out, F, out, nullptr, NPOST(1, 2), MODP(1, 2), 0.5f, nullptr, nullptr); break;
+            r_phase<true, true, true, true>(tidv, XB, F, XB, H, NPOST(lp, sp), MODP(lp, sp), rw, NPRE(ln, sn), MODP(ln, sn)); } break;
+        case 23: r_phase<true, false, true, false>(tidv, XB, F, out, nullptr, NPOST(1, 2), MODP(1, 2), 0.5f, nullptr, nullptr); break;
         case 2: case 9: case 12: case 21: {
             const int w = (ph == 2) ? 0 : (ph == 9) ? 1 : (ph == 12) ? 2 : 3;
             pg8::Gemm g{H, (const bf16_t*)(ws + WS_WIN) + (size_t)w * 5632 * 1024, T_, 2 * DFF, D_}; pg8::StaticOrder S; S.init(T_, 2 * DFF, G, bx);
@@ -635,9 +647,9 @@
             pg8::StaticOrder S; S.init(g.M, g.N, G, bx);
             pg8::gemm_phase<EpiPlain, pg8::StaticOrder, true, true>(L, g, S, E, tidv); } break;
         case 6: mix0_phase(tidv, (const bf16_t*)(ws + WS_Z), (const bf16_t*)(ws + WS_SMALL), a.in[10], a.in[11], a.in[12], (const bf16_t*)(ws + WS_SMALL) + 65536, a.in[14], (bf16_t*)(ws + WS_YCAT), L); break;
-        case 16: s1_phase(tidv, (const bf16_t*)(ws + WS_U), (const bf16_t*)(ws + WS_MW), (bf16_t*)(ws + WS_YI), (float*)(ws + WS_SST), L); break;
+        case 16: s1_phase(tidv, (const bf16_t*)(ws + WS_U), (const bf16_t*)(ws + WS_V), (float*)(ws + WS_SST), L); break;
         case 17: s2_phase(tidv, (const float*)(ws + WS_SST), (const float*)(ws + WS_LAML), (bf16_t*)(ws + WS_XS)); break;
-        case 18: s3_phase(tidv, (const bf16_t*)(ws + WS_XS), (const bf16_t*)(ws + WS_V), (const bf16_t*)(ws + WS_YI), (const bf16_t*)(ws + WS_U), a.in[23], (bf16_t*)(ws + WS_G), L); break;
+        case 18: s3_phase(tidv, (const bf16_t*)(ws + WS_XS), (const bf16_t*)(ws + WS_MW), (const bf16_t*)(ws + WS_U), (bf16_t*)(ws + WS_G), L); break;
         case 19: { pg8::Gemm g{(const bf16_t*)(ws + WS_G), (const bf16_t*)(ws + WS_GLU), T_, 2 * D_, D_}; pg8::StaticOrder S; S.init(T_, 2 * D_, G, bx);
             EpiGated<1> E{F, D_}; pg8::gemm_phase<EpiGated<1>, pg8::StaticOrder, true, true>(L, g, S, E, tidv); } break;
         default: break;
```

New measurement: 1.617 ms. -6.1%, faster.
